# Kernel optimization log

Measured on AMD Instinct MI355X. Metric: run time of the kernel, lower is better.

The kernel has to match this reference:

```python
"""Hybrid streaming encoder (Hymba-style parallel head groups), one inference step over DEPTH layers.

Each layer (single mixer sub-layer):
  shift, scale, gate = split(SiLU(c) @ W_ada + b_ada)
  h = RMSNorm(x) * (1 + scale) + shift
  [q|k|v|z_att|u_ssm|z_ssm|u_pool|z_pool] = h @ W_in          (one combined input projection)
  y_att  = chunk-band attention (own chunk + 8 previous chunks, clipped relative-position bias)
  y_ssm  = S5 complex-diagonal SSM (ZOH, associative scan) -> Re(C h) + D u -> GELU -> GLU
  y_pool = multi-scale trailing mean pooling (2/4/8/16) minus token, per-group linear, per-channel scale
  x = x + gate * (concat_b[RMSNorm_b(y_b) * SiLU(z_b)] @ W_out)
final RMSNorm.

Inputs: x_prompt (BATCH, SEQ, D_MODEL), x_sample (DEC_BATCH, DEC_SEQ, D_MODEL),
  c_prompt (BATCH, D_MODEL), c_sample (DEC_BATCH, D_MODEL),
  cache_k, cache_v   (DEPTH, DEC_BATCH, min(PREV_ROWS, PAST_LEN), N_HEADS, HEAD_DIM)
  state_ssm_re, state_ssm_im (DEPTH, DEC_BATCH, SSM_GROUPS, SSM_STATE)
  state_pool         (DEPTH, DEC_BATCH, POOL_HIST, POOL_W)
  then weights stacked over DEPTH.
Cached frames are positions 0..PAST_LEN-1, sample frames PAST_LEN..PAST_LEN+DEC_SEQ-1.

Returns (y_prompt (BATCH, SEQ, D_MODEL), y_sample (DEC_BATCH, DEC_SEQ, D_MODEL),
  new_k_prompt, new_v_prompt         (DEPTH, BATCH, min(PREV_ROWS, SEQ), N_HEADS, HEAD_DIM)
  new_ssm_re_prompt, new_ssm_im_prompt (DEPTH, BATCH, SSM_GROUPS, SSM_STATE)
  new_pool_prompt                    (DEPTH, BATCH, POOL_HIST, POOL_W)
  new_k_sample, new_v_sample         (DEPTH, DEC_BATCH, DEC_SEQ, N_HEADS, HEAD_DIM)
  new_ssm_re_sample, new_ssm_im_sample (DEPTH, DEC_BATCH, SSM_GROUPS, SSM_STATE)
  new_pool_sample                    (DEPTH, DEC_BATCH, POOL_HIST, POOL_W))
"""
import numpy as np
import jax
import jax.numpy as jnp
from jax import lax

D_MODEL = 2048
BATCH = 8
SEQ = 4096
DEPTH = 4
DEC_BATCH = 32
DEC_SEQ = 64
PAST_LEN = 1024

CHUNK = 64
MIX_W = D_MODEL
ATT_W = MIX_W // 2
SSM_W = MIX_W // 4
POOL_W = MIX_W - ATT_W - SSM_W
N_HEADS = 16
HEAD_DIM = ATT_W // N_HEADS
N_PREV_CHUNKS = 8
PREV_ROWS = N_PREV_CHUNKS * CHUNK
BAND_ROWS = PREV_ROWS + CHUNK
REL_CLIP = 256
SSM_GC = 16
SSM_GROUPS = SSM_W // SSM_GC
SSM_STATE = 64
DT_MIN = 1e-3
DT_MAX = 1e-1
POOL_WINDOWS = (2, 4, 8, 16)
POOL_GROUP_W = POOL_W // len(POOL_WINDOWS)
POOL_HIST = max(POOL_WINDOWS) - 1
IN_COLS = 4 * ATT_W + 2 * SSM_W + 2 * POOL_W
IN_SPLITS = (ATT_W, 2 * ATT_W, 3 * ATT_W, 4 * ATT_W, 4 * ATT_W + SSM_W,
             4 * ATT_W + 2 * SSM_W, 4 * ATT_W + 2 * SSM_W + POOL_W)
EPS = 1e-6
NEG_INF = -1e30


def rmsnorm(x, g):
    xf = x.astype(jnp.float32)
    y = xf * lax.rsqrt(jnp.mean(xf * xf, axis=-1, keepdims=True) + EPS)
    return y.astype(x.dtype) * g


def chunk_band_attention(q, k, v, hist_k, hist_v, start_pos, rel_bias):
    B, L, H, Dh = q.shape
    W = hist_k.shape[1]
    n_chunks = -(-L // CHUNK)
    tail = n_chunks * CHUNK - L
    lead = PREV_ROWS - W
    end_pos = start_pos + L

    def extend(hist, new):
        return jnp.concatenate([jnp.zeros((B, lead, H, Dh), new.dtype), hist.astype(new.dtype), new,
                                jnp.zeros((B, tail, H, Dh), new.dtype)], axis=1)

    k_ext = extend(hist_k, k)
    v_ext = extend(hist_v, v)
    q_pad = jnp.pad(q, ((0, 0), (0, tail), (0, 0), (0, 0)))
    scale = HEAD_DIM ** -0.5

    def one_chunk(n):
        q0 = n * CHUNK
        qc = lax.dynamic_slice_in_dim(q_pad, q0, CHUNK, axis=1)
        kc = lax.dynamic_slice_in_dim(k_ext, q0, BAND_ROWS, axis=1)
        vc = lax.dynamic_slice_in_dim(v_ext, q0, BAND_ROWS, axis=1)
        q_pos = start_pos + q0 + jnp.arange(CHUNK)
        k_pos = start_pos - PREV_ROWS + q0 + jnp.arange(BAND_ROWS)
        q_ch = q_pos // CHUNK
        k_ch = k_pos // CHUNK
        mask = ((k_pos >= 0)[None, :] & (k_pos < end_pos)[None, :]
                & (k_ch[None, :] <= q_ch[:, None]) & (k_ch[None, :] >= q_ch[:, None] - N_PREV_CHUNKS))
        rel = jnp.clip(q_pos[:, None] - k_pos[None, :], -REL_CLIP, REL_CLIP) + REL_CLIP
        bias = rel_bias[:, rel].astype(jnp.float32)
        s = jnp.einsum('bqhd,bkhd->bhqk', qc, kc, preferred_element_type=jnp.float32) * scale + bias
        s = jnp.where(mask[None, None], s, NEG_INF)
        p = jax.nn.softmax(s, axis=-1).astype(vc.dtype)
        return jnp.einsum('bhqk,bkhd->bqhd', p, vc)

    out = lax.map(one_chunk, jnp.arange(n_chunks))
    out = jnp.moveaxis(out, 0, 1).reshape(B, n_chunks * CHUNK, H, Dh)
    return out[:, :L]


def _complex_affine_combine(e1, e2):
    a1r, a1i, b1r, b1i = e1
    a2r, a2i, b2r, b2i = e2
    ar = a2r * a1r - a2i * a1i
    ai = a2r * a1i + a2i * a1r
    br = a2r * b1r - a2i * b1i + b2r
    bi = a2r * b1i + a2i * b1r + b2i
    return ar, ai, br, bi


def s5_branch(u, h0_re, h0_im, a_re, a_im, log_dt, b_re, b_im, c_re, c_im, d_skip, w_glu, b_glu):
    f32 = jnp.float32
    Bsz, L, _ = u.shape
    uf = u.astype(f32).reshape(Bsz, L, SSM_GROUPS, SSM_GC)
    dt = jnp.exp(log_dt.astype(f32))[:, None]
    ar, ai = a_re.astype(f32), a_im.astype(f32)
    mag = jnp.exp(ar * dt)
    ang = ai * dt
    abar_r, abar_i = mag * jnp.cos(ang), mag * jnp.sin(ang)
    den = ar * ar + ai * ai
    nr, ni = abar_r - 1.0, abar_i
    coef_r = (nr * ar + ni * ai) / den
    coef_i = (ni * ar - nr * ai) / den
    br, bi = b_re.astype(f32), b_im.astype(f32)
    bbar_r = coef_r[..., None] * br - coef_i[..., None] * bi
    bbar_i = coef_r[..., None] * bi + coef_i[..., None] * br
    bu_r = jnp.einsum('blgc,gpc->blgp', uf, bbar_r)
    bu_i = jnp.einsum('blgc,gpc->blgp', uf, bbar_i)
    h0r, h0i = h0_re.astype(f32), h0_im.astype(f32)
    bu_r = bu_r.at[:, 0].add(abar_r * h0r - abar_i * h0i)
    bu_i = bu_i.at[:, 0].add(abar_r * h0i + abar_i * h0r)
    a_seq_r = jnp.broadcast_to(abar_r, (1, L, SSM_GROUPS, SSM_STATE))
    a_seq_i = jnp.broadcast_to(abar_i, (1, L, SSM_GROUPS, SSM_STATE))
    _, _, hr, hi = lax.associative_scan(_complex_affine_combine, (a_seq_r, a_seq_i, bu_r, bu_i), axis=1)
    y = (jnp.einsum('blgp,gcp->blgc', hr, c_re.astype(f32))
         - jnp.einsum('blgp,gcp->blgc', hi, c_im.astype(f32))
         + d_skip.astype(f32) * uf).reshape(Bsz, L, SSM_W)
    g = jax.nn.gelu(y)
    gl = g @ w_glu.astype(f32) + b_glu.astype(f32)
    out = gl[..., :SSM_W] * jax.nn.sigmoid(gl[..., SSM_W:])
    return out.astype(u.dtype), hr[:, -1], hi[:, -1]


def pool_mix(ext, first_pos, w_pool, pool_scale):
    f32 = jnp.float32
    B, E, _ = ext.shape
    L = E - POOL_HIST
    ef = ext.astype(f32)
    cs = jnp.concatenate([jnp.zeros((B, 1, POOL_W), f32), jnp.cumsum(ef, axis=1)], axis=1)
    pos = first_pos + POOL_HIST + jnp.arange(L)
    tok = ef[:, POOL_HIST:]
    outs = []
    for g, w in enumerate(POOL_WINDOWS):
        lo, hi = g * POOL_GROUP_W, (g + 1) * POOL_GROUP_W
        wsum = cs[:, POOL_HIST + 1:POOL_HIST + 1 + L, lo:hi] - cs[:, POOL_HIST + 1 - w:POOL_HIST + 1 - w + L, lo:hi]
        cnt = jnp.minimum(w, pos + 1).astype(f32)
        diff = wsum / cnt[None, :, None] - tok[..., lo:hi]
        outs.append(jnp.einsum('blc,cd->bld', diff, w_pool[g].astype(f32)))
    return (jnp.concatenate(outs, axis=-1) * pool_scale.astype(f32)).astype(ext.dtype)


def trunk_layer(x, c, hist_k, hist_v, h0_re, h0_im, pool_hist, start_pos,
                norm_g, w_ada, b_ada, w_in, rel_bias, a_re, a_im, log_dt, b_re, b_im, c_re, c_im,
                d_skip, w_glu, b_glu, w_pool, pool_scale, branch_g, w_out):
    B, L, _ = x.shape
    mod = jax.nn.silu(c) @ w_ada + b_ada
    shift, scale, gate = jnp.split(mod, 3, axis=-1)
    h = rmsnorm(x, norm_g) * (1.0 + scale[:, None]) + shift[:, None]
    proj = h @ w_in
    q, k, v, z_att, u_ssm, z_ssm, u_pool, z_pool = jnp.split(proj, IN_SPLITS, axis=-1)
    hd = (B, L, N_HEADS, HEAD_DIM)
    q, k, v = q.reshape(hd), k.reshape(hd), v.reshape(hd)
    y_att = chunk_band_attention(q, k, v, hist_k, hist_v, start_pos, rel_bias).reshape(B, L, ATT_W)
    y_ssm, hT_re, hT_im = s5_branch(u_ssm, h0_re, h0_im, a_re, a_im, log_dt, b_re, b_im,
                                    c_re, c_im, d_skip, w_glu, b_glu)
    pool_ext = jnp.concatenate([pool_hist.astype(u_pool.dtype), u_pool], axis=1)
    y_pool = pool_mix(pool_ext, start_pos - POOL_HIST, w_pool, pool_scale)
    g_att, g_ssm, g_pool = jnp.split(branch_g, (ATT_W, ATT_W + SSM_W))
    y = jnp.concatenate([rmsnorm(y_att, g_att) * jax.nn.silu(z_att),
                         rmsnorm(y_ssm, g_ssm) * jax.nn.silu(z_ssm),
                         rmsnorm(y_pool, g_pool) * jax.nn.silu(z_pool)], axis=-1)
    x = x + gate[:, None] * (y @ w_out)
    return x, k, v, hT_re, hT_im, pool_ext[:, -POOL_HIST:]


def setup_inputs(seed: int = 0) -> dict:
    key = jax.random.key(seed)
    ks = iter(jax.random.split(key, 40))
    f32 = jnp.float32

    def nrm(shape, s):
        return s * jax.random.normal(next(ks), shape, f32)

    att_hist = min(PREV_ROWS, PAST_LEN)
    n_idx = jnp.arange(SSM_STATE, dtype=f32)
    return {
        'x_prompt': nrm((BATCH, SEQ, D_MODEL), 1.0),
        'x_sample': nrm((DEC_BATCH, DEC_SEQ, D_MODEL), 1.0),
        'c_prompt': nrm((BATCH, D_MODEL), 1.0),
        'c_sample': nrm((DEC_BATCH, D_MODEL), 1.0),
        'cache_k': nrm((DEPTH, DEC_BATCH, att_hist, N_HEADS, HEAD_DIM), 1.0),
        'cache_v': nrm((DEPTH, DEC_BATCH, att_hist, N_HEADS, HEAD_DIM), 1.0),
        'state_ssm_re': nrm((DEPTH, DEC_BATCH, SSM_GROUPS, SSM_STATE), 0.1),
        'state_ssm_im': nrm((DEPTH, DEC_BATCH, SSM_GROUPS, SSM_STATE), 0.1),
        'state_pool': nrm((DEPTH, DEC_BATCH, POOL_HIST, POOL_W), 1.0),
        'norm_g': 1.0 + nrm((DEPTH, D_MODEL), 0.05),
        'w_ada': nrm((DEPTH, D_MODEL, 3 * D_MODEL), 0.5 * D_MODEL ** -0.5),
        'b_ada': nrm((DEPTH, 3 * D_MODEL), 0.02),
        'w_in': nrm((DEPTH, D_MODEL, IN_COLS), D_MODEL ** -0.5),
        'rel_bias': nrm((DEPTH, N_HEADS, 2 * REL_CLIP + 1), 0.5),
        'ssm_a_re': -0.5 + nrm((DEPTH, SSM_GROUPS, SSM_STATE), 0.01),
        'ssm_a_im': jnp.pi * n_idx + nrm((DEPTH, SSM_GROUPS, SSM_STATE), 0.01),
        'ssm_log_dt': jax.random.uniform(next(ks), (DEPTH, SSM_GROUPS), f32,
                                         minval=float(np.log(DT_MIN)), maxval=float(np.log(DT_MAX))),
        'ssm_b_re': nrm((DEPTH, SSM_GROUPS, SSM_STATE, SSM_GC), SSM_GC ** -0.5),
        'ssm_b_im': nrm((DEPTH, SSM_GROUPS, SSM_STATE, SSM_GC), SSM_GC ** -0.5),
        'ssm_c_re': nrm((DEPTH, SSM_GROUPS, SSM_GC, SSM_STATE), SSM_STATE ** -0.5),
        'ssm_c_im': nrm((DEPTH, SSM_GROUPS, SSM_GC, SSM_STATE), SSM_STATE ** -0.5),
        'ssm_d': nrm((DEPTH, SSM_GROUPS, SSM_GC), 0.5),
        'w_glu': nrm((DEPTH, SSM_W, 2 * SSM_W), SSM_W ** -0.5),
        'b_glu': nrm((DEPTH, 2 * SSM_W), 0.02),
        'w_pool': nrm((DEPTH, len(POOL_WINDOWS), POOL_GROUP_W, POOL_GROUP_W), POOL_GROUP_W ** -0.5),
        'pool_scale': 1.0 + nrm((DEPTH, POOL_W), 0.1),
        'branch_norm_g': 1.0 + nrm((DEPTH, MIX_W), 0.05),
        'w_out': nrm((DEPTH, MIX_W, D_MODEL), MIX_W ** -0.5),
        'final_norm_g': 1.0 + nrm((D_MODEL,), 0.05),
    }


def reference(x_prompt, x_sample, c_prompt, c_sample, cache_k, cache_v, state_ssm_re, state_ssm_im,
              state_pool, norm_g, w_ada, b_ada, w_in, rel_bias, ssm_a_re, ssm_a_im, ssm_log_dt,
              ssm_b_re, ssm_b_im, ssm_c_re, ssm_c_im, ssm_d, w_glu, b_glu, w_pool, pool_scale,
              branch_norm_g, w_out, final_norm_g):
    Bp, Lp, _ = x_prompt.shape
    keep = min(PREV_ROWS, Lp)
    hk0 = jnp.zeros((Bp, 0, N_HEADS, HEAD_DIM), x_prompt.dtype)
    h00 = jnp.zeros((Bp, SSM_GROUPS, SSM_STATE), jnp.float32)
    ph0 = jnp.zeros((Bp, POOL_HIST, POOL_W), x_prompt.dtype)
    xp, xs = x_prompt, x_sample
    kp_l, vp_l, srp_l, sip_l, pp_l = [], [], [], [], []
    ks_l, vs_l, srs_l, sis_l, ps_l = [], [], [], [], []
    for l in range(DEPTH):
        lw = (norm_g[l], w_ada[l], b_ada[l], w_in[l], rel_bias[l], ssm_a_re[l], ssm_a_im[l],
              ssm_log_dt[l], ssm_b_re[l], ssm_b_im[l], ssm_c_re[l], ssm_c_im[l], ssm_d[l],
              w_glu[l], b_glu[l], w_pool[l], pool_scale[l], branch_norm_g[l], w_out[l])
        xp, k_p, v_p, sr_p, si_p, pool_p = trunk_layer(xp, c_prompt, hk0, hk0, h00, h00, ph0, 0, *lw)
        kp_l.append(k_p[:, Lp - keep:])
        vp_l.append(v_p[:, Lp - keep:])
        srp_l.append(sr_p)
        sip_l.append(si_p)
        pp_l.append(pool_p)
        xs, k_s, v_s, sr_s, si_s, pool_s = trunk_layer(xs, c_sample, cache_k[l], cache_v[l], state_ssm_re[l],
                                                       state_ssm_im[l], state_pool[l], PAST_LEN, *lw)
        ks_l.append(k_s)
        vs_l.append(v_s)
        srs_l.append(sr_s)
        sis_l.append(si_s)
        ps_l.append(pool_s)
    y_prompt = rmsnorm(xp, final_norm_g)
    y_sample = rmsnorm(xs, final_norm_g)
    return (y_prompt, y_sample,
            jnp.stack(kp_l), jnp.stack(vp_l), jnp.stack(srp_l), jnp.stack(sip_l), jnp.stack(pp_l),
            jnp.stack(ks_l), jnp.stack(vs_l), jnp.stack(srs_l), jnp.stack(sis_l), jnp.stack(ps_l))
```

## Files before the change

### kernel.hip

```cpp
#include <hip/hip_runtime.h>
#include <cstdio>
#include <cstdint>
namespace pg8 {
#define PG8_LAS __attribute__((address_space(3)))
typedef unsigned short bf16_t;
typedef short bf16x8 __attribute__((ext_vector_type(8)));
typedef float f32x4 __attribute__((ext_vector_type(4)));
typedef unsigned u32x4 __attribute__((ext_vector_type(4)));
constexpr int BM = 256, BK = 64, HALF = 128, HTB = HALF * BK * 2  , STAGE_BYTES = 8 * HTB, NXCD = 8, WGM = 8;

__host__ __device__ __forceinline__ int lds_byte(int r, int c) { const int st = (r >> 4) * 2 + (c >> 5), rr = r & 15, cc = c & 31, ob = rr * 64 + cc * 2; return st * 1024 + (ob ^ (((ob >> 9) & 1) << 5)); }
__host__ __device__ __forceinline__ void stage_rc(int b, int& R, int& C) { const int st = b / 1024, sb = b % 1024, swz = sb ^ (((sb >> 9) & 1) << 5); R = (st >> 1) * 16 + swz / 64; C = (st & 1) * 32 + (swz % 64) / 2; }
__host__ __device__ __forceinline__ int perm32(int rho) { const int n = rho >> 4, i = rho & 15; return 8 * (i >> 2) + 4 * n + (i & 3); }

struct Unit { int pm, pn; };
struct Gemm { const bf16_t* A; const bf16_t* Bt; int M, N, K; };

struct StaticOrder {
    int nM, nN, nwg, G, c;
    __host__ __device__ void init(int M, int N, int G_, int c_) { nM = M / BM; nN = N / BM; nwg = nM * nN; G = G_; c = c_; }
    __host__ __device__ bool next(int i, Unit& u) const {
        const long L = (long)i * G + c; if (L >= nwg) return false;
        int wgid = (int)L; { const int q = nwg / NXCD, r = nwg % NXCD, xcd = wgid % NXCD, off = wgid / NXCD; wgid = (xcd < r ? xcd * (q + 1) : r * (q + 1) + (xcd - r) * q) + off; }
        const int nig = WGM * nN, gid = wgid / nig, fm = gid * WGM, gsz = (nM - fm) < WGM ? (nM - fm) : WGM;
        u.pm = fm + ((wgid % nig) % gsz); u.pn = (wgid % nig) / gsz; return true;
    }
    __device__ __forceinline__ void a_ready(const Unit&) const {}
    __device__ __forceinline__ void done(const Unit&) const {}
};

__device__ __forceinline__ unsigned cvt_pk_bf16(float lo, float hi) { unsigned r; asm volatile("v_cvt_pk_bf16_f32 %0, %1, %2" : "=v"(r) : "v"(lo), "v"(hi)); return r; }
typedef float f32x2 __attribute__((ext_vector_type(2)));
struct EpiProj {
    static constexpr bool PERM = true, AFTER_DRAIN = false;
    bf16_t* O; float* kp; float* vp; float* ks; float* vs;
    __device__ __forceinline__ void operator()(const f32x4 (&acc)[2][2][4][2], const Unit& u, int wr, int wc, int fr, int fq) const {
        const int lrow0 = wr * 64 + fr, col0 = u.pn * BM + wc * 32 + 8 * fq;
        float* fo = nullptr;
        const bool isk = (u.pn >= 4 && u.pn < 8), isv = (u.pn >= 8 && u.pn < 12);
        if (isk || isv) {
            if (u.pm >= 128) fo = (isk ? ks : vs) + (size_t)(u.pm - 128) * 256 * 1024;
            else if ((u.pm & 15) >= 14) fo = (isk ? kp : vp) + ((size_t)(u.pm >> 4) * 512 + (size_t)((u.pm & 15) - 14) * 256) * 1024;
        }
        const int fcol0 = (u.pn & 3) * 256 + wc * 32 + 8 * fq;
#pragma unroll
        for (int ai = 0; ai < 2; ++ai)
#pragma unroll
            for (int m = 0; m < 4; ++m) { const int lr = lrow0 + ai * HALF + m * 16; bf16_t* rowp = O + (size_t)(u.pm * BM + lr) * 6144 + col0;
#pragma unroll
                for (int bj = 0; bj < 2; ++bj) { const f32x4 v0 = acc[ai][bj][m][0], v1 = acc[ai][bj][m][1];
                    u32x4 w; w.x = cvt_pk_bf16(v0[0], v0[1]); w.y = cvt_pk_bf16(v0[2], v0[3]); w.z = cvt_pk_bf16(v1[0], v1[1]); w.w = cvt_pk_bf16(v1[2], v1[3]);
                    *(u32x4*)(rowp + bj * HALF) = w; } }
        if (fo) {
            float* fb = fo + (size_t)lrow0 * 1024 + fcol0;
#pragma unroll
            for (int ai = 0; ai < 2; ++ai)
#pragma unroll
                for (int m = 0; m < 4; ++m)
#pragma unroll
                    for (int bj = 0; bj < 2; ++bj) { float* fp = fb + (ai * HALF + m * 16) * 1024 + bj * HALF; *(f32x4*)fp = acc[ai][bj][m][0]; *(f32x4*)(fp + 4) = acc[ai][bj][m][1]; }
        }
    }
};
struct EpiRes {
    static constexpr bool PERM = false, AFTER_DRAIN = false;
    const float* xin_p; const float* xin_s; float* xout; const float* gate;
    __device__ __forceinline__ void operator()(const f32x4 (&acc)[2][2][4][2], const Unit& u, int wr, int wc, int fr, int fq) const {
        const int col0 = u.pn * BM + wc * 32 + 4 * fq;
#pragma unroll
        for (int ai = 0; ai < 2; ++ai) {
            const int brow = (u.pm < 128) ? (u.pm >> 4) : (8 + (u.pm - 128) * 4 + 2 * ai + wr);
            f32x4 gv[2][2];
#pragma unroll
            for (int bj = 0; bj < 2; ++bj)
#pragma unroll
                for (int n = 0; n < 2; ++n) gv[bj][n] = *(const f32x4*)(gate + (size_t)brow * 6144 + col0 + bj * HALF + n * 16);
#pragma unroll
            for (int m = 0; m < 4; ++m) { const int r = u.pm * BM + ai * HALF + wr * 64 + m * 16 + fr;
                const float* xi = (u.pm < 128) ? (xin_p + (size_t)r * 2048) : (xin_s + (size_t)(r - 32768) * 2048); float* xo = xout + (size_t)r * 2048;
#pragma unroll
                for (int bj = 0; bj < 2; ++bj)
#pragma unroll
                    for (int n = 0; n < 2; ++n) { const f32x4 xv = *(const f32x4*)(xi + col0 + bj * HALF + n * 16); *(f32x4*)(xo + col0 + bj * HALF + n * 16) = xv + gv[bj][n] * acc[ai][bj][m][n]; }
                asm volatile("" ::: "memory"); }
        }
    }
};

template <class Epi, class Sched, bool ALIGN_EPI = false, bool SP2 = false>
__device__ __forceinline__ void gemm_phase(PG8_LAS unsigned char* lds, const Gemm g, const Sched& S, const Epi& E) {
    int tid_ = threadIdx.x; asm volatile("" : "+v"(tid_));
    const int tid = tid_, wid = __builtin_amdgcn_readfirstlane(tid >> 6), lane = tid & 63, wr = wid >> 2, wc = wid & 3, fr = lane & 15, fq = lane >> 4;
    const int K = g.K, nt = K / BK;
    unsigned voffA[2], voffB[2];
#pragma unroll
    for (int i = 0; i < 2; ++i) { int R, C; stage_rc(tid * 16 + i * 8192, R, C); const int Rb = Epi::PERM ? ((R & ~31) + perm32(R & 31)) : R;
        voffA[i] = (unsigned)(R * K + C) * 2u; voffB[i] = (unsigned)(Rb * K + C) * 2u; }
    const size_t kstep = (size_t)(BK * 2);
    const size_t hstep = (size_t)HALF * K * 2;
    const size_t tstep = 2 * hstep;
    const unsigned ldsw = (unsigned)wid * 1024u;
    const int aoff = lds_byte(wr * 64 + fr, fq * 8), boff = lds_byte(wc * 32 + fr, fq * 8);
#define PG8_SA(b, h) (((b) * 2 + (h)) * HTB)
#define PG8_SB(b, h) ((4 + (b) * 2 + (h)) * HTB)
#define PG8_STAGE(bufoff, gbase, voff) do { _Pragma("unroll") for (int _i = 0; _i < 2; ++_i) \
        __builtin_amdgcn_global_load_lds((const unsigned*)((const char*)(gbase) + (voff)[_i]), (PG8_LAS unsigned*)(lds + (bufoff) + ldsw + _i * 8192), 16, 0, 0); } while (0)
#define PG8_LDA(dst, b, h) do { _Pragma("unroll") for (int m = 0; m < 4; ++m) _Pragma("unroll") for (int k = 0; k < 2; ++k) dst[m][k] = *(const PG8_LAS bf16x8*)(lds + PG8_SA(b, h) + aoff + m * 2048 + k * 1024); } while (0)
#define PG8_LDB(dst, b, h) do { _Pragma("unroll") for (int n = 0; n < 2; ++n) _Pragma("unroll") for (int k = 0; k < 2; ++k) dst[n][k] = *(const PG8_LAS bf16x8*)(lds + PG8_SB(b, h) + boff + n * 2048 + k * 1024); } while (0)
#define PG8_MMA(ai, bj, At, Bt) do { __builtin_amdgcn_s_setprio(1); _Pragma("unroll") for (int m = 0; m < 4; ++m) _Pragma("unroll") for (int n = 0; n < 2; ++n) _Pragma("unroll") for (int k = 0; k < 2; ++k) \
        acc[ai][bj][m][n] = __builtin_amdgcn_mfma_f32_16x16x32_bf16(Bt[n][k], At[m][k], acc[ai][bj][m][n], 0, 0, 0); __builtin_amdgcn_s_setprio(0); } while (0)
#define PG8_WAIT_V(n) asm volatile("s_waitcnt vmcnt(" #n ")" ::: "memory")
#define PG8_WAIT_L(n) asm volatile("s_waitcnt lgkmcnt(" #n ")" ::: "memory")
#define PG8_BAR __builtin_amdgcn_s_barrier()
#define PG8_SCHED __builtin_amdgcn_sched_barrier(0)
    Unit cur, nxt; int ui = 0;
    if (!S.next(0, cur)) return;
    f32x4 acc[2][2][4][2];
#pragma unroll
    for (int a = 0; a < 2; ++a)
#pragma unroll
        for (int b = 0; b < 2; ++b)
#pragma unroll
            for (int m = 0; m < 4; ++m)
#pragma unroll
                for (int n = 0; n < 2; ++n) acc[a][b][m][n] = (f32x4){0.f, 0.f, 0.f, 0.f};
    bf16x8 At[4][2], B0[2][2], B1[2][2];
    const char* cA = (const char*)g.A + (size_t)cur.pm * tstep; const char* cB = (const char*)g.Bt + (size_t)cur.pn * tstep;
    S.a_ready(cur);
    if constexpr (SP2) {
        PG8_STAGE(PG8_SB(0, 0), cB, voffB); PG8_STAGE(PG8_SB(0, 1), cB + hstep, voffB); PG8_STAGE(PG8_SA(0, 0), cA, voffA); PG8_STAGE(PG8_SA(0, 1), cA + hstep, voffA);
        if (wr == 1) PG8_BAR;
        PG8_WAIT_V(2); PG8_BAR;
        PG8_STAGE(PG8_SB(1, 0), cB + kstep, voffB); PG8_STAGE(PG8_SA(1, 0), cA + kstep, voffA); PG8_STAGE(PG8_SB(1, 1), cB + hstep + kstep, voffB);
        PG8_WAIT_V(6); PG8_BAR;
    } else {
        PG8_STAGE(PG8_SB(0, 0), cB, voffB); PG8_STAGE(PG8_SA(0, 0), cA, voffA); PG8_STAGE(PG8_SB(0, 1), cB + hstep, voffB); PG8_STAGE(PG8_SA(0, 1), cA + hstep, voffA);
        if (wr == 1) PG8_BAR;
        PG8_WAIT_V(4); PG8_BAR;
        PG8_STAGE(PG8_SB(1, 0), cB + kstep, voffB); PG8_STAGE(PG8_SA(1, 0), cA + kstep, voffA); PG8_STAGE(PG8_SB(1, 1), cB + hstep + kstep, voffB);
        PG8_WAIT_V(6); PG8_BAR;
    }
    for (;;) {
        const bool has_next = S.next(ui + 1, nxt);
        const char* nA = has_next ? (const char*)g.A + (size_t)nxt.pm * tstep : cA; const char* nB = has_next ? (const char*)g.Bt + (size_t)nxt.pn * tstep : cB;
        for (int t = 0; t < nt; t += 2) {
            const bool last = (t == nt - 2);
            const char* a1 = cA + (size_t)(t + 1) * kstep;
            const char* a2 = last ? nA : cA + (size_t)(t + 2) * kstep; const char* b2 = last ? nB : cB + (size_t)(t + 2) * kstep;
            const char* a3 = a2 + kstep; const char* b3 = b2 + kstep;
            if (last && has_next) S.a_ready(nxt);
            if constexpr (SP2) {
            PG8_LDB(B0, 0, 0); PG8_LDB(B1, 0, 1); PG8_SCHED; PG8_LDA(At, 0, 0); PG8_STAGE(PG8_SA(1, 1), a1 + hstep, voffA);
            PG8_WAIT_V(8); PG8_WAIT_L(0); PG8_BAR; PG8_MMA(0, 0, At, B0); PG8_MMA(0, 1, At, B1); PG8_BAR; PG8_SCHED;
            PG8_LDA(At, 0, 1); PG8_STAGE(PG8_SB(0, 0), b2, voffB); PG8_STAGE(PG8_SB(0, 1), b2 + hstep, voffB); PG8_STAGE(PG8_SA(0, 0), a2, voffA);
            PG8_WAIT_V(8); PG8_WAIT_L(0); PG8_BAR; PG8_MMA(1, 0, At, B0); PG8_MMA(1, 1, At, B1); PG8_BAR; PG8_SCHED;
            PG8_LDB(B0, 1, 0); PG8_LDB(B1, 1, 1); PG8_SCHED; PG8_LDA(At, 1, 0); PG8_STAGE(PG8_SA(0, 1), a2 + hstep, voffA);
            PG8_WAIT_V(8); PG8_WAIT_L(0); PG8_BAR; PG8_MMA(0, 0, At, B0); PG8_MMA(0, 1, At, B1); PG8_BAR; PG8_SCHED;
            PG8_LDA(At, 1, 1); PG8_STAGE(PG8_SB(1, 0), b3, voffB); PG8_STAGE(PG8_SB(1, 1), b3 + hstep, voffB); PG8_STAGE(PG8_SA(1, 0), a3, voffA);
            PG8_WAIT_V(8); PG8_WAIT_L(0); PG8_BAR; PG8_MMA(1, 0, At, B0); PG8_MMA(1, 1, At, B1); PG8_BAR; PG8_SCHED;
            } else {
            PG8_LDB(B0, 0, 0); PG8_SCHED; PG8_LDA(At, 0, 0); PG8_STAGE(PG8_SA(1, 1), a1 + hstep, voffA);
            PG8_WAIT_L(8); PG8_BAR; PG8_WAIT_L(0); PG8_MMA(0, 0, At, B0); PG8_BAR; PG8_SCHED;
            PG8_LDB(B1, 0, 1); PG8_STAGE(PG8_SB(0, 0), b2, voffB);
            PG8_BAR; PG8_WAIT_L(0); PG8_MMA(0, 1, At, B1); PG8_BAR;
            PG8_LDA(At, 0, 1); PG8_STAGE(PG8_SA(0, 0), a2, voffA);
            PG8_BAR; PG8_WAIT_L(0); PG8_MMA(1, 0, At, B0); PG8_BAR; PG8_SCHED;
            PG8_STAGE(PG8_SB(0, 1), b2 + hstep, voffB);
            PG8_WAIT_V(6); PG8_BAR; PG8_MMA(1, 1, At, B1); PG8_BAR;
            PG8_LDB(B0, 1, 0); PG8_SCHED; PG8_LDA(At, 1, 0); PG8_STAGE(PG8_SA(0, 1), a2 + hstep, voffA);
            PG8_WAIT_L(8); PG8_BAR; PG8_WAIT_L(0); PG8_MMA(0, 0, At, B0); PG8_BAR; PG8_SCHED;
            PG8_LDB(B1, 1, 1); PG8_STAGE(PG8_SB(1, 0), b3, voffB);
            PG8_BAR; PG8_WAIT_L(0); PG8_MMA(0, 1, At, B1); PG8_BAR;
            PG8_LDA(At, 1, 1); PG8_STAGE(PG8_SA(1, 0), a3, voffA);
            PG8_BAR; PG8_WAIT_L(0); PG8_MMA(1, 0, At, B0); PG8_BAR; PG8_SCHED;
            PG8_STAGE(PG8_SB(1, 1), b3 + hstep, voffB);
            PG8_WAIT_V(6); PG8_BAR; PG8_MMA(1, 1, At, B1); PG8_BAR;
            }
        }
        if constexpr (ALIGN_EPI) { if (wr == 0) PG8_BAR; }
        if constexpr (!Epi::AFTER_DRAIN) { E(acc, cur, wr, wc, fr, fq); S.done(cur); }
        if (!has_next) break;
#pragma unroll
        for (int a = 0; a < 2; ++a)
#pragma unroll
            for (int b = 0; b < 2; ++b)
#pragma unroll
                for (int m = 0; m < 4; ++m)
#pragma unroll
                    for (int n = 0; n < 2; ++n) acc[a][b][m][n] = (f32x4){0.f, 0.f, 0.f, 0.f};
        cur = nxt; cA = nA; cB = nB; ++ui;
        if constexpr (ALIGN_EPI) { if (wr == 1) PG8_BAR; }
    }
    PG8_WAIT_V(0);
    if constexpr (!ALIGN_EPI) { if (wr == 0) PG8_BAR; }
    PG8_BAR;
    if constexpr (Epi::AFTER_DRAIN) { E.fused(acc, cur, wr, wc, fr, fq, lds, wid, lane); S.done(cur); }
#undef PG8_SA
#undef PG8_SB
#undef PG8_STAGE
#undef PG8_LDA
#undef PG8_LDB
#undef PG8_MMA
#undef PG8_WAIT_V
#undef PG8_WAIT_L
#undef PG8_BAR
#undef PG8_SCHED
}
}
#define LAS __attribute__((address_space(3)))
#define XB_TMO      128
#define XB_XCNT(j)  (256  + 64 * (j))
#define XB_XSUB(j)  (1280 + 64 * (j))
#define XB_XGEN(j)  (2304 + 64 * (j))
#define XB_TOP      3328
#define XB_TOPGEN   3392
#define XCD_BAR_WORDS 3456
#define XB_SPIN_CAP (1u << 18)
#define LAS __attribute__((address_space(3)))

__device__ __forceinline__ unsigned xb_ld(unsigned* p)              { return __hip_atomic_load(p, __ATOMIC_RELAXED, __HIP_MEMORY_SCOPE_AGENT); }
__device__ __forceinline__ unsigned xb_add(unsigned* p, unsigned v) { return __hip_atomic_fetch_add(p, v, __ATOMIC_RELAXED, __HIP_MEMORY_SCOPE_AGENT); }
__device__ __forceinline__ unsigned xb_xcc_id() { return (unsigned)__builtin_amdgcn_s_getreg((3 << 11) | 20) & 0xFu; }
#define XB_SPIN(cond, bar) do { unsigned _sp = 0; while (cond) { __builtin_amdgcn_s_sleep(1); \
    if ((++_sp & 255u) == 0u) { if (xb_ld(&(bar)[XB_TMO])) break; if (_sp > XB_SPIN_CAP) { atomicAdd(&(bar)[XB_TMO], 1u); break; } } } } while (0)

struct XcdBarrier {
    unsigned* bar; unsigned x;
    volatile LAS unsigned* st;
};

__device__ __forceinline__ XcdBarrier xcd_barrier_post(unsigned* bar, volatile LAS unsigned* st) {
    XcdBarrier b; b.bar = bar; b.x = xb_xcc_id(); b.st = st;
    if (threadIdx.x == 0) (void)xb_add(&bar[XB_XCNT(b.x)], 1u);
    return b;
}
__device__ __forceinline__ void xcd_barrier_complete(unsigned* bar, unsigned x, unsigned& nloc, unsigned& nx) {
    const unsigned G = gridDim.x * gridDim.y * gridDim.z;
    unsigned sum, cnt, mine, sp = 0u;
    for (;;) {
        sum = 0u; cnt = 0u; mine = 0u;
#pragma unroll
        for (unsigned j = 0; j < 16; ++j) { const unsigned c = xb_ld(&bar[XB_XCNT(j)]); sum += c; cnt += (c > 0u) ? 1u : 0u; mine = (j == x) ? c : mine; }
        if (sum == G) break;
        __builtin_amdgcn_s_sleep(1);
        if ((++sp & 255u) == 0u) { if (xb_ld(&bar[XB_TMO])) break; if (sp > XB_SPIN_CAP) { atomicAdd(&bar[XB_TMO], 1u); break; } }
    }
    nloc = mine > 0u ? mine : 1u; nx = cnt > 0u ? cnt : 1u;
}

__device__ __forceinline__ void xcd_barrier(const XcdBarrier& b) {
    asm volatile("s_waitcnt vmcnt(0)" ::: "memory");
    __syncthreads();
    if (threadIdx.x == 0) {
        unsigned* bar = b.bar;
        __builtin_amdgcn_s_waitcnt(0);
        unsigned nloc = b.st[0], nx = b.st[1];
        if (nloc == 0u) { xcd_barrier_complete(bar, b.x, nloc, nx); b.st[0] = nloc; b.st[1] = nx; }
        const unsigned old = xb_add(&bar[XB_XSUB(b.x)], 1u);
        const unsigned gen = old / nloc;
        if (old + 1u == (gen + 1u) * nloc) {
            __builtin_amdgcn_fence(__ATOMIC_RELEASE, "agent");
            asm volatile("s_waitcnt vmcnt(0)" ::: "memory");
            const unsigned og = xb_add(&bar[XB_TOP], 1u);
            const unsigned tg = og / nx;
            if (og + 1u == (tg + 1u) * nx) xb_add(&bar[XB_TOPGEN], 1u);
            else XB_SPIN(xb_ld(&bar[XB_TOPGEN]) == tg, bar);
            __builtin_amdgcn_fence(__ATOMIC_ACQUIRE, "agent");
            xb_add(&bar[XB_XGEN(b.x)], 1u);
            asm volatile("s_waitcnt vmcnt(0)" ::: "memory");
        } else {
            XB_SPIN(xb_ld(&bar[XB_XGEN(b.x)]) == gen, bar);
            __builtin_amdgcn_fence(__ATOMIC_ACQUIRE, "agent");
            asm volatile("s_waitcnt vmcnt(0)" ::: "memory");
        }
    }
    __syncthreads();
}

constexpr int DM = 2048, NIN = 6144, MP = 32768, MS = 2048, MT = MP + MS, DEPTH = 4;
constexpr int NBP = 8, LP = 4096, NBS = 32, LSQ = 64;
constexpr int COL_Q = 0, COL_K = 1024, COL_V = 2048, COL_ZA = 3072, COL_US = 4096, COL_ZS = 4608, COL_UP = 5120, COL_ZP = 5632;
constexpr float EPSN = 1e-6f, LOG2E = 1.4426950408889634f;
constexpr size_t O_YP = 0, O_YS = O_YP + (size_t)MP * DM, O_KP = O_YS + (size_t)MS * DM, O_VP = O_KP + (size_t)DEPTH * NBP * 512 * 1024,
    O_SRP = O_VP + (size_t)DEPTH * NBP * 512 * 1024, O_SIP = O_SRP + (size_t)DEPTH * NBP * 2048, O_PP = O_SIP + (size_t)DEPTH * NBP * 2048,
    O_KS = O_PP + (size_t)DEPTH * NBP * 15 * 512, O_VS = O_KS + (size_t)DEPTH * NBS * 64 * 1024, O_SRS = O_VS + (size_t)DEPTH * NBS * 64 * 1024,
    O_SIS = O_SRS + (size_t)DEPTH * NBS * 2048, O_PS = O_SIS + (size_t)DEPTH * NBS * 2048, O_END = O_PS + (size_t)DEPTH * NBS * 15 * 512;
enum { I_XP = 0, I_XS, I_CP, I_CS, I_CK, I_CV, I_SRE, I_SIM, I_SPOOL, I_NORMG, I_WADA, I_BADA, I_WIN, I_RELB, I_AR, I_AI, I_LDT, I_BR, I_BI, I_CR, I_CI, I_SD, I_WGLU, I_BGLU,
       I_WPOOL, I_PSCALE, I_BNG, I_WOUT, I_FNG, N_IN };
constexpr size_t MiB = 1u << 20;
constexpr size_t WS_CTL = 0, WS_MOD = 1 * MiB, ZERO_BYTES = 5 * MiB, WS_SSMP = 5 * MiB, SSMP_LAYER = 512 * 1024, WS_WGLU = 7 * MiB, WS_WPOOL = 11 * MiB, WS_SLOC = 12 * MiB,
    WS_WOUT = 20 * MiB, WS_WIN = 52 * MiB, WS_HY = 148 * MiB, WS_PROJ = 284 * MiB, WS_KC = 692 * MiB, WS_VC = 820 * MiB, WS_END = 948 * MiB;
constexpr size_t SSMP_ABAR = 0, SSMP_ABAR64 = 16384, SSMP_BF = 32768, SSMP_CF = 32768 + 131072;
constexpr int CW_BAR = 4096, CW_Q = 16384;
constexpr int LDS_BYTES = 147456, MISC_OFF = LDS_BYTES - 64;
constexpr int NPH = 2 + 5 * DEPTH;

#define GAS __attribute__((address_space(1)))
typedef unsigned short bf16;
typedef unsigned v4u __attribute__((ext_vector_type(4)));
typedef unsigned v2u __attribute__((ext_vector_type(2)));
typedef float f32x4 __attribute__((ext_vector_type(4)));
typedef float f32x16 __attribute__((ext_vector_type(16)));
typedef short bf16x8 __attribute__((ext_vector_type(8)));
typedef short s16x4 __attribute__((ext_vector_type(4)));
typedef float f32x2_t __attribute__((ext_vector_type(2)));
typedef __bf16 bf16x2_t __attribute__((ext_vector_type(2)));
#define DI __device__ __forceinline__
DI unsigned pk2(float lo, float hi) { f32x2_t v = {lo, hi}; bf16x2_t b = __builtin_convertvector(v, bf16x2_t); return __builtin_bit_cast(unsigned, b); }
DI float bflo(unsigned u) { return __uint_as_float(u << 16); }
DI float bfhi(unsigned u) { return __uint_as_float(u & 0xffff0000u); }
DI float ex2(float x) { return __builtin_amdgcn_exp2f(x); }
DI float rcpf_(float x) { return __builtin_amdgcn_rcpf(x); }
DI float silu_f(float z) { return z * rcpf_(1.f + ex2(-LOG2E * z)); }
DI float sigm_f(float z) { return rcpf_(1.f + ex2(-LOG2E * z)); }
DI float gelu_tanh_f(float x) { const float t = x + 0.044715f * x * x * x; return x * rcpf_(1.f + ex2(-(1.5957691216057308f * LOG2E) * t)); }
DI float xh_max(float v) { auto rr = __builtin_amdgcn_permlane32_swap(__float_as_uint(v), __float_as_uint(v), false, false); return fmaxf(__uint_as_float(rr[0]), __uint_as_float(rr[1])); }
DI float xh_sum(float v) { auto rr = __builtin_amdgcn_permlane32_swap(__float_as_uint(v), __float_as_uint(v), false, false); return __uint_as_float(rr[0]) + __uint_as_float(rr[1]); }
DI float wave_sum(float v) {
#pragma unroll
    for (int o = 1; o < 64; o <<= 1) v += __shfl_xor(v, o);
    return v; }
DI f32x16 mfma32(bf16x8 a, bf16x8 b, f32x16 c) { return __builtin_amdgcn_mfma_f32_32x32x16_bf16(a, b, c, 0, 0, 0); }
DI f32x4 mfma16(bf16x8 a, bf16x8 b, f32x4 c) { return __builtin_amdgcn_mfma_f32_16x16x32_bf16(a, b, c, 0, 0, 0); }
typedef short v4i16_t __attribute__((ext_vector_type(4)));
DI s16x4 lds_tr(LAS const unsigned char* p) { return __builtin_bit_cast(s16x4, __builtin_amdgcn_ds_read_tr16_b64_v4i16((LAS v4i16_t*)p)); }
DI bf16x8 zero8() { return (bf16x8){0, 0, 0, 0, 0, 0, 0, 0}; }
DI bf16x8 ld8(const bf16* p) { return *(const bf16x8*)p; }
DI void unpack8(v4u w, float (&f)[8]) { f[0] = bflo(w.x); f[1] = bfhi(w.x); f[2] = bflo(w.y); f[3] = bfhi(w.y); f[4] = bflo(w.z); f[5] = bfhi(w.z); f[6] = bflo(w.w); f[7] = bfhi(w.w); }

struct Args { const float* in[N_IN]; float* out; unsigned char* ws; int ph_lo, ph_hi; };
static_assert(sizeof(Args) == (N_IN + 2) * 8 + 8, "Args has no padding");

DI int otid() { int t = threadIdx.x; asm volatile("" : "+v"(t)); return t; }
struct Ctx {
    const float* const* in; float* out; unsigned char* ws; LAS unsigned char* lds;
    int tid, lane, wave, G, bid;
    bf16* HY; bf16* PROJ; bf16* KC; bf16* VC; bf16* WIN; bf16* WOUT; float* MOD; unsigned* ctl;
};

DI void fresh(Ctx& C) { C.tid = otid(); C.lane = C.tid & 63; C.wave = __builtin_amdgcn_readfirstlane(C.tid >> 6); }
DI void p0_mod_unit(const Ctx& C0, int u) {
    Ctx C = C0; fresh(C);
    const int l = u / 96, rem = u % 96, cb = rem >> 3, ke = rem & 7, k0 = ke * 256;
    LAS float* sc = (LAS float*)C.lds;
    for (int idx = C.tid; idx < 256 * 40; idx += 512) { const int r = idx >> 8, kk = idx & 255;
        const float cv = (r < 8) ? C.in[I_CP][r * DM + k0 + kk] : C.in[I_CS][(r - 8) * DM + k0 + kk]; sc[kk * 40 + r] = silu_f(cv); }
    __syncthreads();
    const int j = cb * 512 + C.tid;
    const float* W = C.in[I_WADA] + (size_t)l * DM * NIN + (size_t)k0 * NIN + j;
    float acc[40];
#pragma unroll
    for (int r = 0; r < 40; ++r) acc[r] = 0.f;
    for (int kk = 0; kk < 256; kk += 4) {
        float w[4];
#pragma unroll
        for (int q = 0; q < 4; ++q) w[q] = W[(size_t)(kk + q) * NIN];
#pragma unroll
        for (int q = 0; q < 4; ++q) { const LAS f32x4* s = (const LAS f32x4*)(sc + (kk + q) * 40);
#pragma unroll
            for (int t = 0; t < 10; ++t) { const f32x4 v = s[t]; acc[4 * t] += v.x * w[q]; acc[4 * t + 1] += v.y * w[q]; acc[4 * t + 2] += v.z * w[q]; acc[4 * t + 3] += v.w * w[q]; } }
    }
    float* M = (float*)(C.ws + WS_MOD) + (size_t)l * 40 * NIN + j;
    const float bias = (ke == 0) ? C.in[I_BADA][l * NIN + j] : 0.f;
#pragma unroll
    for (int r = 0; r < 40; ++r) unsafeAtomicAdd(M + (size_t)r * NIN, acc[r] + bias);
    __syncthreads();
}
DI void p0_transpose_item(const float* W, int K, int N, bf16* WT, LAS float* scr, int item, int lane) {
    const int nblk = N / 32, kb = item / nblk, nb = item % nblk, k0 = 64 * kb, n0 = 32 * nb;
#pragma unroll 8
    for (int i = 0; i < 32; ++i) { const int kk = 2 * i + (lane >> 5); scr[kk * 33 + (lane & 31)] = W[(size_t)(k0 + kk) * N + n0 + (lane & 31)]; }
    asm volatile("s_waitcnt lgkmcnt(0)" ::: "memory");
    const int c = lane & 7;
#pragma unroll
    for (int j = 0; j < 4; ++j) { const int n = (lane >> 3) + 8 * j; const LAS float* s = scr + (8 * c) * 33 + n;
        v4u o; o.x = pk2(s[0 * 33], s[1 * 33]); o.y = pk2(s[2 * 33], s[3 * 33]); o.z = pk2(s[4 * 33], s[5 * 33]); o.w = pk2(s[6 * 33], s[7 * 33]);
        *(v4u*)(WT + (size_t)(n0 + n) * K + k0 + 8 * c) = o; }
    asm volatile("s_waitcnt lgkmcnt(0)" ::: "memory");
}
DI void p0_ssm_params(const Ctx& C, int l, int g, int lane) {
    unsigned char* blk = C.ws + WS_SSMP + (size_t)l * SSMP_LAYER;
    const int gp = (l * 32 + g) * 64 + lane;
    const float dt = expf(C.in[I_LDT][l * 32 + g]);
    const float ar = C.in[I_AR][gp], ai = C.in[I_AI][gp];
    const float x = ar * dt, ang = ai * dt;
    float sn, cs; sincosf(ang, &sn, &cs);
    const float mag = expf(x), em1 = expm1f(x);
    const float abr = mag * cs, abi = mag * sn;
    float sh, ch; sincosf(0.5f * ang, &sh, &ch); (void)ch;
    const float nr = em1 * cs - 2.f * sh * sh, ni = abi;
    const float den = ar * ar + ai * ai;
    const float cr = (nr * ar + ni * ai) / den, ci = (ni * ar - nr * ai) / den;
    float* AB = (float*)(blk + SSMP_ABAR) + g * 128; AB[lane] = abr; AB[64 + lane] = abi;
    { float s64, c64; sincosf(64.f * ang, &s64, &c64); const float m64 = expf(64.f * x); float* A6 = (float*)(blk + SSMP_ABAR64) + g * 128; A6[lane] = m64 * c64; A6[64 + lane] = m64 * s64; }
    const float* br = C.in[I_BR] + (size_t)gp * 16; const float* bi = C.in[I_BI] + (size_t)gp * 16;
    float bbr[16], bbi[16];
#pragma unroll
    for (int c = 0; c < 16; ++c) { const float b_r = br[c], b_i = bi[c]; bbr[c] = cr * b_r - ci * b_i; bbi[c] = cr * b_i + ci * b_r; }
    v4u* BF = (v4u*)(blk + SSMP_BF) + (size_t)g * 4 * 64;
#pragma unroll
    for (int half = 0; half < 2; ++half) {
        v4u o; o.x = pk2(bbr[8 * half], bbr[8 * half + 1]); o.y = pk2(bbr[8 * half + 2], bbr[8 * half + 3]); o.z = pk2(bbr[8 * half + 4], bbr[8 * half + 5]); o.w = pk2(bbr[8 * half + 6], bbr[8 * half + 7]);
        BF[(0 + half) * 64 + lane] = o;
        o.x = pk2(bbi[8 * half], bbi[8 * half + 1]); o.y = pk2(bbi[8 * half + 2], bbi[8 * half + 3]); o.z = pk2(bbi[8 * half + 4], bbi[8 * half + 5]); o.w = pk2(bbi[8 * half + 6], bbi[8 * half + 7]);
        BF[(2 + half) * 64 + lane] = o; }
    v4u* CF = (v4u*)(blk + SSMP_CF) + (size_t)g * 4 * 64;
    const int c = lane & 15, kq = lane >> 4;
    const float* crp = C.in[I_CR] + ((size_t)(l * 32 + g) * 16 + c) * 64; const float* cip = C.in[I_CI] + ((size_t)(l * 32 + g) * 16 + c) * 64;
#pragma unroll
    for (int kap = 0; kap < 4; ++kap) { const int p0 = 16 * kap + 4 * kq;
        v4u o; o.x = pk2(crp[p0], -cip[p0]); o.y = pk2(crp[p0 + 1], -cip[p0 + 1]); o.z = pk2(crp[p0 + 2], -cip[p0 + 2]); o.w = pk2(crp[p0 + 3], -cip[p0 + 3]);
        CF[kap * 64 + lane] = o; }
}
DI void p0_prologue(const Ctx& C0) {
    for (int u = C0.bid; u < 384; u += C0.G) p0_mod_unit(C0, u);
    __syncthreads();
    Ctx C = C0; fresh(C);
    const int gw = C.bid * 8 + C.wave, NGW = C.G * 8, lane = C.lane;
    LAS float* scr = (LAS float*)(C.lds + C.wave * 16384);
    constexpr int I_IN = (DM / 64) * (NIN / 32), I_OUT = (DM / 64) * (DM / 32);
    for (int it = gw; it < DEPTH * (I_IN + I_OUT); it += NGW) {
        const int l = it / (I_IN + I_OUT), r = it % (I_IN + I_OUT);
        if (r < I_IN) p0_transpose_item(C.in[I_WIN] + (size_t)l * DM * NIN, DM, NIN, C.WIN + (size_t)l * NIN * DM, scr, r, lane);
        else p0_transpose_item(C.in[I_WOUT] + (size_t)l * DM * DM, DM, DM, C.WOUT + (size_t)l * DM * DM, scr, r - I_IN, lane);
    }
    for (int it = gw; it < DEPTH * 1024; it += NGW) { const int l = it >> 10, ct = (it >> 5) & 31, kap = it & 31;
        const float* w = C.in[I_WGLU] + (size_t)l * 512 * 1024 + (size_t)(16 * kap + 8 * (lane >> 5)) * 1024 + 32 * ct + (lane & 31);
        v4u o; o.x = pk2(w[0], w[1024]); o.y = pk2(w[2048], w[3072]); o.z = pk2(w[4096], w[5120]); o.w = pk2(w[6144], w[7168]);
        ((v4u*)(C.ws + WS_WGLU))[(size_t)it * 64 + lane] = o; }
    for (int it = gw; it < DEPTH * 128; it += NGW) { const int lg = it >> 5, ct = (it >> 3) & 3, kap = it & 7;
        const float* w = C.in[I_WPOOL] + (size_t)lg * 128 * 128 + (size_t)(16 * kap + 8 * (lane >> 5)) * 128 + 32 * ct + (lane & 31);
        v4u o; o.x = pk2(w[0], w[128]); o.y = pk2(w[256], w[384]); o.z = pk2(w[512], w[640]); o.w = pk2(w[768], w[896]);
        ((v4u*)(C.ws + WS_WPOOL))[(size_t)it * 64 + lane] = o; }
    for (int it = gw; it < DEPTH * 32; it += NGW) p0_ssm_params(C, it >> 5, it & 31, lane);
    { const size_t n8 = (size_t)DEPTH * NBS * 512 * 1024 / 8; const size_t stride = (size_t)C.G * 512;
      for (size_t i = (size_t)C.bid * 512 + C.tid; i < 2 * n8; i += stride) { const bool isv = i >= n8; const size_t e = (isv ? i - n8 : i) * 8;
          const float* s = (isv ? C.in[I_CV] : C.in[I_CK]) + e; const f32x4 a = *(const f32x4*)s, b = *(const f32x4*)(s + 4);
          v4u o; o.x = pk2(a.x, a.y); o.y = pk2(a.z, a.w); o.z = pk2(b.x, b.y); o.w = pk2(b.z, b.w); *(v4u*)((isv ? C.VC : C.KC) + e) = o; } }
}

DI void norm_phase(const Ctx& C0, int l) {
    Ctx C = C0; fresh(C);
    const int gw = C.bid * 8 + C.wave, NGW = C.G * 8, lane = C.lane;
    const int rpw = (MT + NGW - 1) / NGW;
    const bool fin = (l == DEPTH);
    const float* gvec = fin ? C.in[I_FNG] : C.in[I_NORMG] + (size_t)l * DM;
    for (int i = 0; i < rpw; ++i) { const int m = gw * rpw + i; if (m >= MT) break;
        const float* xr = (l == 0) ? (m < MP ? C.in[I_XP] + (size_t)m * DM : C.in[I_XS] + (size_t)(m - MP) * DM) : C.out + (size_t)m * DM;
        const f32x4* x4 = (const f32x4*)xr + lane;
        f32x4 v[8]; float s = 0.f;
#pragma unroll
        for (int j = 0; j < 8; ++j) { v[j] = x4[64 * j]; s += (v[j].x * v[j].x + v[j].y * v[j].y) + (v[j].z * v[j].z + v[j].w * v[j].w); }
        const float rstd = rsqrtf(wave_sum(s) * (1.f / DM) + EPSN);
        if (fin) { f32x4* o4 = (f32x4*)(C.out + (size_t)m * DM) + lane;
#pragma unroll
            for (int j = 0; j < 8; ++j) { const f32x4 g = ((const f32x4*)gvec)[lane + 64 * j]; o4[64 * j] = v[j] * rstd * g; } }
        else { const int brow = (m < MP) ? (m >> 12) : 8 + ((m - MP) >> 6);
            const float* md = C.MOD + ((size_t)l * 40 + brow) * NIN;
            v2u* o8 = (v2u*)(C.HY + (size_t)m * DM) + lane;
#pragma unroll
            for (int j = 0; j < 8; ++j) { const f32x4 g = ((const f32x4*)gvec)[lane + 64 * j], sh = ((const f32x4*)md)[lane + 64 * j], sc = ((const f32x4*)(md + DM))[lane + 64 * j];
                const f32x4 h = v[j] * rstd * g * (sc + 1.f) + sh; v2u o; o.x = pk2(h.x, h.y); o.y = pk2(h.z, h.w); o8[64 * j] = o; } }
    }
}

constexpr int ROWP = 1040;
DI void branch_tail(const Ctx& C, int l, int row0, LAS unsigned char* ST, LAS float* ssq, LAS float* rstd_l, int zcol, int ycol) {
    if (C.tid < 64) { float t = 0.f;
#pragma unroll
        for (int w = 0; w < 8; ++w) t += ssq[w * 64 + C.tid];
        rstd_l[C.tid] = rsqrtf(t * (1.f / 512.f) + EPSN); }
    __syncthreads();
    const float* gb = C.in[I_BNG] + (size_t)l * DM + ycol;
#pragma unroll 2
    for (int it = 0; it < 8; ++it) { const int idx = C.tid + 512 * it, row = idx >> 6, ch = idx & 63;
        const v4u raw = *(const LAS v4u*)(ST + row * ROWP + ch * 16);
        const v4u zz = *(const v4u*)(C.PROJ + (size_t)(row0 + row) * NIN + zcol + ch * 8);
        const f32x4 g0 = *(const f32x4*)(gb + ch * 8), g1 = *(const f32x4*)(gb + ch * 8 + 4);
        float r[8], z[8]; unpack8(raw, r); unpack8(zz, z); const float rs = rstd_l[row];
        const float gg[8] = {g0.x, g0.y, g0.z, g0.w, g1.x, g1.y, g1.z, g1.w}; float o[8];
#pragma unroll
        for (int e = 0; e < 8; ++e) o[e] = r[e] * rs * gg[e] * silu_f(z[e]);
        v4u w; w.x = pk2(o[0], o[1]); w.y = pk2(o[2], o[3]); w.z = pk2(o[4], o[5]); w.w = pk2(o[6], o[7]);
        *(v4u*)(C.HY + (size_t)(row0 + row) * DM + ycol + ch * 8) = w; }
    __syncthreads();
}

struct SsmGroup { float ar, ai; bf16x8 bf[4]; };
DI void ssm_load_group(const Ctx& C, int l, int g, int lane, SsmGroup& S) {
    const unsigned char* blk = C.ws + WS_SSMP + (size_t)l * SSMP_LAYER;
    const float* AB = (const float*)(blk + SSMP_ABAR) + g * 128; S.ar = AB[lane]; S.ai = AB[64 + lane];
    const bf16x8* BF = (const bf16x8*)(blk + SSMP_BF) + (size_t)g * 4 * 64;
#pragma unroll
    for (int f = 0; f < 4; ++f) S.bf[f] = BF[f * 64 + lane];
}
DI void ssm_bu_block(const Ctx& C, const SsmGroup& S, int rowblk, int g, int lane, f32x16& dre, f32x16& dim) {
    const int i = lane & 31, kh = lane >> 5, ti = 4 * (i >> 3) + (i & 3); const bool act = ((i >> 2) & 1) == kh;
    const bf16* src = C.PROJ + (size_t)(rowblk + ti) * NIN + COL_US + 16 * g;
    bf16x8 a0 = ld8(src), a1 = ld8(src + 8);
    if (!act) { a0 = zero8(); a1 = zero8(); }
    const f32x16 z = {};
    dre = mfma32(a0, S.bf[0], z); dre = mfma32(a1, S.bf[1], dre);
    dim = mfma32(a0, S.bf[2], z); dim = mfma32(a1, S.bf[3], dim);
}
DI void ssm_local_unit(const Ctx& C0, int l, int u) {
    Ctx C = C0; fresh(C);
    const int lane = C.lane, row0 = (u >> 6) * LP + (u & 63) * 64;
    float* SL = (float*)(C.ws + WS_SLOC) + (size_t)u * 4096;
    for (int gi = 0; gi < 4; ++gi) { const int g = C.wave * 4 + gi;
        SsmGroup S; ssm_load_group(C, l, g, lane, S);
        float hr = 0.f, hi = 0.f;
        for (int blk = 0; blk < 4; ++blk) { f32x16 dre, dim; ssm_bu_block(C, S, row0 + 16 * blk, g, lane, dre, dim);
#pragma unroll
            for (int r = 0; r < 16; ++r) { const float nr = S.ar * hr - S.ai * hi + dre[r], ni = S.ar * hi + S.ai * hr + dim[r]; hr = nr; hi = ni; } }
        SL[g * 64 + lane] = hr; SL[2048 + g * 64 + lane] = hi; }
}
DI void ssm_main_unit(const Ctx& C0, int l, int u) {
    Ctx C = C0; fresh(C);
    const int lane = C.lane, wave = C.wave; const bool samp = u >= 512;
    const int b = samp ? u - 512 : (u >> 6), n = samp ? 0 : (u & 63), row0 = samp ? MP + 64 * b : b * LP + 64 * n;
    LAS unsigned char* GG = C.lds; LAS unsigned char* HT = C.lds + 64 * ROWP + wave * 4352;
    LAS float* ssq = (LAS float*)(C.lds + 64 * ROWP + 8 * 4352); LAS float* rstd_l = ssq + 512;
    const unsigned char* blk_p = C.ws + WS_SSMP + (size_t)l * SSMP_LAYER;
#pragma unroll 1
    for (int gi = 0; gi < 4; ++gi) { const int g = wave * 4 + gi;
        SsmGroup S; ssm_load_group(C, l, g, lane, S);
        bf16x8 cf[4]; { const bf16x8* CF = (const bf16x8*)(blk_p + SSMP_CF) + (size_t)g * 4 * 64;
#pragma unroll
            for (int k = 0; k < 4; ++k) cf[k] = CF[k * 64 + lane]; }
        const int t16 = lane & 15, kq = lane >> 4;
        const f32x4 dsk = *(const f32x4*)(C.in[I_SD] + (size_t)(l * 32 + g) * 16 + 4 * kq);
        float hr, hi;
        if (samp) { hr = C.in[I_SRE][((size_t)(l * NBS + b) * 32 + g) * 64 + lane]; hi = C.in[I_SIM][((size_t)(l * NBS + b) * 32 + g) * 64 + lane]; }
        else { const float* A6 = (const float*)(blk_p + SSMP_ABAR64) + g * 128; const float a6r = A6[lane], a6i = A6[64 + lane]; hr = 0.f; hi = 0.f;
            const float* SL = (const float*)(C.ws + WS_SLOC) + (size_t)(b * 64) * 4096 + g * 64 + lane;
            for (int j = 0; j < n; ++j) { const float sr = SL[(size_t)j * 4096], si = SL[(size_t)j * 4096 + 2048];
                const float nr = a6r * hr - a6i * hi + sr, ni = a6r * hi + a6i * hr + si; hr = nr; hi = ni; } }
#pragma unroll 1
        for (int blk = 0; blk < 4; ++blk) { f32x16 dre, dim; ssm_bu_block(C, S, row0 + 16 * blk, g, lane, dre, dim);
#pragma unroll
            for (int r = 0; r < 16; ++r) { const float nr = S.ar * hr - S.ai * hi + dre[r], ni = S.ar * hi + S.ai * hr + dim[r]; hr = nr; hi = ni;
                *(LAS unsigned*)(HT + r * 272 + lane * 4) = pk2(nr, ni); }
            f32x4 yt = {0.f, 0.f, 0.f, 0.f};
#pragma unroll
            for (int k = 0; k < 4; ++k) { const bf16x8 hb = *(const LAS bf16x8*)(HT + t16 * 272 + (32 * k + 8 * kq) * 2); yt = mfma16(cf[k], hb, yt); }
            const v2u uu = *(const v2u*)(C.PROJ + (size_t)(row0 + 16 * blk + t16) * NIN + COL_US + 16 * g + 4 * kq);
            const float y0 = gelu_tanh_f(yt[0] + dsk[0] * bflo(uu.x)), y1 = gelu_tanh_f(yt[1] + dsk[1] * bfhi(uu.x)), y2 = gelu_tanh_f(yt[2] + dsk[2] * bflo(uu.y)), y3 = gelu_tanh_f(yt[3] + dsk[3] * bfhi(uu.y));
            v2u o; o.x = pk2(y0, y1); o.y = pk2(y2, y3);
            *(LAS v2u*)(GG + (16 * blk + t16) * ROWP + (16 * g + 4 * kq) * 2) = o; }
        if (samp || n == 63) { float* ore = C.out + (samp ? O_SRS + ((size_t)(l * NBS + b) * 2048) : O_SRP + ((size_t)(l * NBP + b) * 2048)) + g * 64 + lane;
            float* oim = C.out + (samp ? O_SIS + ((size_t)(l * NBS + b) * 2048) : O_SIP + ((size_t)(l * NBP + b) * 2048)) + g * 64 + lane; *ore = hr; *oim = hi; }
    }
    __syncthreads();
    const int hi5 = lane >> 5, r32 = lane & 31;
    f32x16 acc[4][2];
#pragma unroll
    for (int c = 0; c < 4; ++c) { acc[c][0] = f32x16{}; acc[c][1] = f32x16{}; }
    const bf16x8* WG = (const bf16x8*)(C.ws + WS_WGLU) + (size_t)l * 1024 * 64 + lane;
#pragma unroll 2
    for (int kap = 0; kap < 32; ++kap) {
        bf16x8 af[4], bt[2];
#pragma unroll
        for (int c = 0; c < 4; ++c) { const int ct = (c < 2) ? (2 * wave + c) : (16 + 2 * wave + (c - 2)); af[c] = WG[(size_t)(ct * 32 + kap) * 64]; }
#pragma unroll
        for (int tt = 0; tt < 2; ++tt) bt[tt] = *(const LAS bf16x8*)(GG + (32 * tt + r32) * ROWP + (16 * kap + 8 * hi5) * 2);
#pragma unroll
        for (int c = 0; c < 4; ++c)
#pragma unroll
            for (int tt = 0; tt < 2; ++tt) acc[c][tt] = mfma32(af[c], bt[tt], acc[c][tt]);
    }
    const float* bg = C.in[I_BGLU] + (size_t)l * 1024;
    float sq[2] = {0.f, 0.f};
#pragma unroll
    for (int c = 0; c < 2; ++c)
#pragma unroll
        for (int rr = 0; rr < 4; ++rr) { const int ch0 = 64 * wave + 32 * c + 8 * rr + 4 * hi5; const f32x4 bv = *(const f32x4*)(bg + ch0), bgt = *(const f32x4*)(bg + 512 + ch0);
#pragma unroll
            for (int tt = 0; tt < 2; ++tt)
#pragma unroll
                for (int e = 0; e < 4; ++e) { const float o = (acc[c][tt][4 * rr + e] + bv[e]) * sigm_f(acc[2 + c][tt][4 * rr + e] + bgt[e]); acc[c][tt][4 * rr + e] = o; sq[tt] += o * o; } }
#pragma unroll
    for (int tt = 0; tt < 2; ++tt) { const float t = xh_sum(sq[tt]); if (hi5 == 0) ssq[wave * 64 + 32 * tt + r32] = t; }
    __syncthreads();
#pragma unroll
    for (int c = 0; c < 2; ++c)
#pragma unroll
        for (int rr = 0; rr < 4; ++rr) { const int ch0 = 64 * wave + 32 * c + 8 * rr + 4 * hi5;
#pragma unroll
            for (int tt = 0; tt < 2; ++tt) { v2u o; o.x = pk2(acc[c][tt][4 * rr], acc[c][tt][4 * rr + 1]); o.y = pk2(acc[c][tt][4 * rr + 2], acc[c][tt][4 * rr + 3]);
                *(LAS v2u*)(GG + (32 * tt + r32) * ROWP + ch0 * 2) = o; } }
    __syncthreads();
    branch_tail(C, l, row0, GG, ssq, rstd_l, COL_ZS, 1024);
}

DI void pool_unit(const Ctx& C0, int l, int u) {
    Ctx C = C0; fresh(C);
    const int lane = C.lane, wave = C.wave; const bool samp = u >= 512;
    const int b = samp ? u - 512 : (u >> 6), n = samp ? 0 : (u & 63), row0 = samp ? MP + 64 * b : b * LP + 64 * n;
    LAS unsigned char* DF = C.lds; LAS float* ssq = (LAS float*)(C.lds + 64 * ROWP); LAS float* rstd_l = ssq + 512;
    { const int gi = wave >> 1, w = 2 << gi, ch0 = 128 * gi + 8 * (lane & 15);
      const bool last = samp || n == 63;
      float* po = C.out + (samp ? O_PS + (size_t)(l * NBS + b) * 15 * 512 : O_PP + (size_t)(l * NBP + b) * 15 * 512);
      const float* sp = C.in[I_SPOOL] + (size_t)(l * NBS + b) * 15 * 512;
      for (int it = 0; it < 8; ++it) { const int t = (wave & 1) * 32 + 4 * it + (lane >> 4);
          float sum[8], tok[8];
#pragma unroll
          for (int e = 0; e < 8; ++e) sum[e] = 0.f;
          for (int j = 0; j < w; ++j) { const int rel = t - j; float v[8];
              if (rel >= 0 || (!samp && n > 0)) { unpack8(*(const v4u*)(C.PROJ + (size_t)(row0 + rel) * NIN + COL_UP + ch0), v); }
              else if (samp) { const float* s = sp + (size_t)(15 + rel) * 512 + ch0; const f32x4 a = *(const f32x4*)s, c4 = *(const f32x4*)(s + 4); v[0] = a.x; v[1] = a.y; v[2] = a.z; v[3] = a.w; v[4] = c4.x; v[5] = c4.y; v[6] = c4.z; v[7] = c4.w; }
              else {
#pragma unroll
                  for (int e = 0; e < 8; ++e) v[e] = 0.f; }
#pragma unroll
              for (int e = 0; e < 8; ++e) { sum[e] += v[e]; if (j == 0) tok[e] = v[e]; } }
          const int pos = 64 * n + t; const float cnt = samp ? (float)w : (float)((pos + 1 < w) ? pos + 1 : w), ic = 1.f / cnt;
          float d[8];
#pragma unroll
          for (int e = 0; e < 8; ++e) d[e] = sum[e] * ic - tok[e];
          v4u o; o.x = pk2(d[0], d[1]); o.y = pk2(d[2], d[3]); o.z = pk2(d[4], d[5]); o.w = pk2(d[6], d[7]);
          *(LAS v4u*)(DF + t * ROWP + ch0 * 2) = o;
          if (last && t >= 49) { float* p = po + (size_t)(t - 49) * 512 + ch0; *(f32x4*)p = (f32x4){tok[0], tok[1], tok[2], tok[3]}; *(f32x4*)(p + 4) = (f32x4){tok[4], tok[5], tok[6], tok[7]}; } } }
    __syncthreads();
    const int hi5 = lane >> 5, r32 = lane & 31, gi = wave >> 1;
    f32x16 acc[2][2];
#pragma unroll
    for (int c = 0; c < 2; ++c) { acc[c][0] = f32x16{}; acc[c][1] = f32x16{}; }
    const bf16x8* WP = (const bf16x8*)(C.ws + WS_WPOOL) + (size_t)((l * 4 + gi) * 32) * 64 + lane;
#pragma unroll
    for (int kap = 0; kap < 8; ++kap) { bf16x8 af[2], bt[2];
#pragma unroll
        for (int c = 0; c < 2; ++c) af[c] = WP[(size_t)((2 * (wave & 1) + c) * 8 + kap) * 64];
#pragma unroll
        for (int tt = 0; tt < 2; ++tt) bt[tt] = *(const LAS bf16x8*)(DF + (32 * tt + r32) * ROWP + (128 * gi + 16 * kap + 8 * hi5) * 2);
#pragma unroll
        for (int c = 0; c < 2; ++c)
#pragma unroll
            for (int tt = 0; tt < 2; ++tt) acc[c][tt] = mfma32(af[c], bt[tt], acc[c][tt]); }
    const float* ps = C.in[I_PSCALE] + (size_t)l * 512;
    float sq[2] = {0.f, 0.f};
#pragma unroll
    for (int c = 0; c < 2; ++c)
#pragma unroll
        for (int rr = 0; rr < 4; ++rr) { const int d0 = 128 * gi + 32 * (2 * (wave & 1) + c) + 8 * rr + 4 * hi5; const f32x4 sc = *(const f32x4*)(ps + d0);
#pragma unroll
            for (int tt = 0; tt < 2; ++tt)
#pragma unroll
                for (int e = 0; e < 4; ++e) { const float o = acc[c][tt][4 * rr + e] * sc[e]; acc[c][tt][4 * rr + e] = o; sq[tt] += o * o; } }
#pragma unroll
    for (int tt = 0; tt < 2; ++tt) { const float t = xh_sum(sq[tt]); if (hi5 == 0) ssq[wave * 64 + 32 * tt + r32] = t; }
    __syncthreads();
#pragma unroll
    for (int c = 0; c < 2; ++c)
#pragma unroll
        for (int rr = 0; rr < 4; ++rr) { const int d0 = 128 * gi + 32 * (2 * (wave & 1) + c) + 8 * rr + 4 * hi5;
#pragma unroll
            for (int tt = 0; tt < 2; ++tt) { v2u o; o.x = pk2(acc[c][tt][4 * rr], acc[c][tt][4 * rr + 1]); o.y = pk2(acc[c][tt][4 * rr + 2], acc[c][tt][4 * rr + 3]);
                *(LAS v2u*)(DF + (32 * tt + r32) * ROWP + d0 * 2) = o; } }
    __syncthreads();
    branch_tail(C, l, row0, DF, ssq, rstd_l, COL_ZP, 1536);
}

constexpr int ATT_WB = 10752;
DI void attn_unit(const Ctx& C0, int l, int u) {
    Ctx C = C0; fresh(C);
    const int lane = C.lane, wave = C.wave, r32 = lane & 31, hi = lane >> 5; const bool samp = u < 32;
    const int b = samp ? u : ((u - 32) & 7), n = samp ? 16 : 63 - ((u - 32) >> 3), rq0 = samp ? MP + 64 * b : b * LP + 64 * n;
    const int jstart = samp ? 0 : (n >= 8 ? 0 : 8 - n);
    LAS unsigned char* WL = C.lds + wave * ATT_WB; LAS float* TAB = (LAS float*)(WL + 9216);
    LAS float* ssq = (LAS float*)(C.lds + 8 * ATT_WB); LAS float* rstd_l = ssq + 512;
    const float c1 = 0.125f * LOG2E;
    float ssq_acc[2] = {0.f, 0.f};
    for (int hh = 0; hh < 2; ++hh) { const int h = 2 * wave + hh;
        { const float* rb = C.in[I_RELB] + (size_t)(l * 16 + h) * 513;
#pragma unroll
          for (int k = 0; k < 6; ++k) { const int y = lane + 64 * k; TAB[y] = rb[y < 64 ? 512 : 576 - y] * LOG2E; } }
        const float bconst = C.in[I_RELB][(size_t)(l * 16 + h) * 513 + 512] * LOG2E;
        const bf16* qp = C.PROJ + (size_t)(rq0 + r32) * NIN + COL_Q + h * 64 + 8 * hi;
        f32x16 O[2][2];
#pragma unroll
        for (int db = 0; db < 2; ++db) { O[db][0] = f32x16{}; O[db][1] = f32x16{}; }
        float mrun[2] = {-1e30f, -1e30f}, lrun[2] = {0.f, 0.f};
        for (int j = jstart; j < 9; ++j) {
            const bf16* kp; const bf16* vp; int pitch;
            if (samp && j < 8) { const size_t o = ((size_t)(l * NBS + b) * 512 + 64 * j) * 1024 + h * 64; kp = C.KC + o; vp = C.VC + o; pitch = 1024; }
            else { const size_t row = samp ? (size_t)rq0 : (size_t)(b * LP + 64 * (n - 8 + j)); kp = C.PROJ + row * NIN + COL_K + h * 64; vp = C.PROJ + row * NIN + COL_V + h * 64; pitch = NIN; }
            asm volatile("s_waitcnt lgkmcnt(0)" ::: "memory");
#pragma unroll
            for (int pc = 0; pc < 8; ++pc)
                __builtin_amdgcn_global_load_lds((const unsigned*)(vp + (size_t)(16 * (pc & 3) + (lane >> 2)) * pitch + (pc >> 2) * 32 + (lane & 3) * 8), (LAS unsigned*)(WL + pc * 1024), 16, 0, 0);
            f32x16 S[2][2];
#pragma unroll
            for (int kb = 0; kb < 2; ++kb) { S[kb][0] = f32x16{}; S[kb][1] = f32x16{}; }
#pragma unroll
            for (int k = 0; k < 4; ++k) { const bf16x8 q0 = ld8(qp + 16 * k), q1 = ld8(qp + (size_t)32 * NIN + 16 * k);
#pragma unroll
                for (int kb = 0; kb < 2; ++kb) { const bf16x8 kf = ld8(kp + (size_t)(32 * kb + r32) * pitch + 16 * k + 8 * hi);
                    S[kb][0] = mfma32(kf, q0, S[kb][0]); S[kb][1] = mfma32(kf, q1, S[kb][1]); } }
            bf16x8 pf[2][4];
            const int L0 = 64 * (8 - j);
#pragma unroll
            for (int qb = 0; qb < 2; ++qb) {
                __builtin_amdgcn_sched_barrier(0);
                float mx = -1e30f;
                if (j <= 3) {
#pragma unroll
                    for (int kb = 0; kb < 2; ++kb)
#pragma unroll
                        for (int r = 0; r < 16; ++r) { const float s = S[kb][qb][r] * c1 + bconst; S[kb][qb][r] = s; mx = fmaxf(mx, s); }
                } else {
                    const int ybase = 320 - L0 - (32 * qb + r32) + 4 * hi;
#pragma unroll
                    for (int kb = 0; kb < 2; ++kb)
#pragma unroll
                        for (int r = 0; r < 16; ++r) { const float s = S[kb][qb][r] * c1 + TAB[ybase + 32 * kb + 8 * (r >> 2) + (r & 3)]; S[kb][qb][r] = s; mx = fmaxf(mx, s); }
                }
                mx = xh_max(mx);
                const float mnew = fmaxf(mrun[qb], mx), alpha = ex2(mrun[qb] - mnew); mrun[qb] = mnew;
                float rs = 0.f;
#pragma unroll
                for (int kb = 0; kb < 2; ++kb)
#pragma unroll
                    for (int r = 0; r < 16; ++r) { const float p = ex2(S[kb][qb][r] - mnew); S[kb][qb][r] = p; rs += p; }
                lrun[qb] = lrun[qb] * alpha + rs;
#pragma unroll
                for (int db = 0; db < 2; ++db)
#pragma unroll
                    for (int r = 0; r < 16; ++r) O[db][qb][r] *= alpha;
#pragma unroll
                for (int ks = 0; ks < 4; ++ks) { const int kb = ks >> 1, s8 = 8 * (ks & 1); v4u w;
                    w.x = pk2(S[kb][qb][s8], S[kb][qb][s8 + 1]); w.y = pk2(S[kb][qb][s8 + 2], S[kb][qb][s8 + 3]); w.z = pk2(S[kb][qb][s8 + 4], S[kb][qb][s8 + 5]); w.w = pk2(S[kb][qb][s8 + 6], S[kb][qb][s8 + 7]);
                    pf[qb][ks] = __builtin_bit_cast(bf16x8, w); }
            }
            __builtin_amdgcn_sched_barrier(0);
            asm volatile("s_waitcnt vmcnt(0)" ::: "memory");
            LAS const unsigned char* vb = WL + (4 * hi + ((lane & 15) >> 2)) * 64 + ((lane >> 4) & 1) * 32 + (lane & 3) * 8;
#pragma unroll
            for (int ks = 0; ks < 4; ++ks)
#pragma unroll
                for (int db = 0; db < 2; ++db) { const s16x4 lo = lds_tr(vb + db * 4096 + ks * 1024), up = lds_tr(vb + db * 4096 + ks * 1024 + 512);
                    const bf16x8 vf = {lo[0], lo[1], lo[2], lo[3], up[0], up[1], up[2], up[3]};
                    O[db][0] = mfma32(vf, pf[0][ks], O[db][0]); O[db][1] = mfma32(vf, pf[1][ks], O[db][1]); }
        }
#pragma unroll
        for (int qb = 0; qb < 2; ++qb) { const float inv = 1.f / xh_sum(lrun[qb]); float sq = 0.f;
#pragma unroll
            for (int db = 0; db < 2; ++db)
#pragma unroll
                for (int rr = 0; rr < 4; ++rr) { float o[4];
#pragma unroll
                    for (int e = 0; e < 4; ++e) { o[e] = O[db][qb][4 * rr + e] * inv; sq += o[e] * o[e]; }
                    v2u w; w.x = pk2(o[0], o[1]); w.y = pk2(o[2], o[3]);
                    *(LAS v2u*)(WL + (32 * qb + r32) * 144 + (32 * db + 8 * rr + 4 * hi) * 2) = w; }
            ssq_acc[qb] += xh_sum(sq); }
#pragma unroll
        for (int it = 0; it < 8; ++it) { const int row = 8 * it + (lane >> 3), ch = lane & 7; const v4u v = *(const LAS v4u*)(WL + row * 144 + ch * 16);
            *(v4u*)(C.HY + (size_t)(rq0 + row) * DM + h * 64 + ch * 8) = v; }
    }
    if (hi == 0) { ssq[wave * 64 + r32] = ssq_acc[0]; ssq[wave * 64 + 32 + r32] = ssq_acc[1]; }
    asm volatile("s_waitcnt vmcnt(0)" ::: "memory");
    __syncthreads();
    if (C.tid < 64) { float t = 0.f;
#pragma unroll
        for (int w = 0; w < 8; ++w) t += ssq[w * 64 + C.tid];
        rstd_l[C.tid] = rsqrtf(t * (1.f / 1024.f) + EPSN); }
    __syncthreads();
    const float* gb = C.in[I_BNG] + (size_t)l * DM;
#pragma unroll 2
    for (int it = 0; it < 16; ++it) { const int idx = C.tid + 512 * it, row = idx >> 7, ch = idx & 127;
        bf16* yp = C.HY + (size_t)(rq0 + row) * DM + ch * 8;
        const v4u raw = *(const v4u*)yp; const v4u zz = *(const v4u*)(C.PROJ + (size_t)(rq0 + row) * NIN + COL_ZA + ch * 8);
        const f32x4 g0 = *(const f32x4*)(gb + ch * 8), g1 = *(const f32x4*)(gb + ch * 8 + 4);
        float r[8], z[8]; unpack8(raw, r); unpack8(zz, z); const float rs = rstd_l[row];
        const float gg[8] = {g0.x, g0.y, g0.z, g0.w, g1.x, g1.y, g1.z, g1.w}; float o[8];
#pragma unroll
        for (int e = 0; e < 8; ++e) o[e] = r[e] * rs * gg[e] * silu_f(z[e]);
        v4u w; w.x = pk2(o[0], o[1]); w.y = pk2(o[2], o[3]); w.z = pk2(o[4], o[5]); w.w = pk2(o[6], o[7]);
        *(v4u*)yp = w; }
    __syncthreads();
}

DI int q_next(const Ctx& C0, unsigned* ctr) {
    Ctx C = C0; fresh(C);
    LAS volatile int* slot = (LAS volatile int*)(C.lds + MISC_OFF + 32);
    if (C.tid == 0) *slot = (int)__hip_atomic_fetch_add(ctr, 1u, __ATOMIC_RELAXED, __HIP_MEMORY_SCOPE_AGENT);
    __syncthreads();
    const int v = *slot;
    __syncthreads();
    return v;
}

__global__ void __launch_bounds__(512, 2) hymba_fwd(Args args) {
    extern __shared__ __attribute__((aligned(16))) unsigned char lds_raw[];
    Ctx C; C.in = args.in; C.out = args.out; C.ws = args.ws; C.lds = (LAS unsigned char*)lds_raw;
    C.tid = threadIdx.x; C.lane = C.tid & 63; C.wave = __builtin_amdgcn_readfirstlane(C.tid >> 6); C.G = gridDim.x; C.bid = blockIdx.x;
    C.HY = (bf16*)(args.ws + WS_HY); C.PROJ = (bf16*)(args.ws + WS_PROJ); C.KC = (bf16*)(args.ws + WS_KC); C.VC = (bf16*)(args.ws + WS_VC);
    C.WIN = (bf16*)(args.ws + WS_WIN); C.WOUT = (bf16*)(args.ws + WS_WOUT); C.MOD = (float*)(args.ws + WS_MOD); C.ctl = (unsigned*)(args.ws + WS_CTL);
    if (C.tid < 16) ((LAS unsigned*)(C.lds + MISC_OFF))[C.tid] = 0u;
    __syncthreads();
    const int lo = args.ph_lo, hi = args.ph_hi;
    const bool multi = (hi - lo) > 1;
    XcdBarrier bar; bar.bar = C.ctl + CW_BAR; bar.x = 0; bar.st = nullptr;
    if (multi) bar = xcd_barrier_post(C.ctl + CW_BAR, (volatile LAS unsigned*)(C.lds + MISC_OFF));
#define IN(k) (lo <= (k) && (k) < hi)
#define SEAM(k) do { if (IN(k) && IN((k) + 1)) xcd_barrier(bar); } while (0)
    int ph = 0;
#ifndef PHM
#define PHM 0xff
#endif
    if ((PHM & 1) && IN(ph)) p0_prologue(C);
    SEAM(ph); ++ph;
    if ((PHM & 2) && IN(ph)) norm_phase(C, 0);
    SEAM(ph); ++ph;
    for (int l = 0; l < DEPTH; ++l) {
        if ((PHM & 4) && IN(ph)) {
            pg8::Gemm g{C.HY, C.WIN + (size_t)l * NIN * DM, MT, NIN, DM}; pg8::StaticOrder S; S.init(MT, NIN, C.G, C.bid);
            pg8::EpiProj E{C.PROJ, C.out + O_KP + (size_t)l * NBP * 512 * 1024, C.out + O_VP + (size_t)l * NBP * 512 * 1024, C.out + O_KS + (size_t)l * NBS * 64 * 1024, C.out + O_VS + (size_t)l * NBS * 64 * 1024};
            pg8::gemm_phase<pg8::EpiProj, pg8::StaticOrder, true, true>(C.lds, g, S, E);
        }
        SEAM(ph); ++ph;
        if ((PHM & 8) && IN(ph)) { for (int u = C.bid; u < 512; u += C.G) ssm_local_unit(C, l, u); }
        SEAM(ph); ++ph;
        if ((PHM & 0x70) && IN(ph)) {
            unsigned* ctr = C.ctl + CW_Q + 64 * 3 * l;
            if (PHM & 0x10) for (;;) { const int u = q_next(C, ctr); if (u >= 544) break; attn_unit(C, l, u); }
            if (PHM & 0x20) for (;;) { const int u = q_next(C, ctr + 64); if (u >= 544) break; ssm_main_unit(C, l, u); }
            if (PHM & 0x40) for (;;) { const int u = q_next(C, ctr + 128); if (u >= 544) break; pool_unit(C, l, u); }
        }
        SEAM(ph); ++ph;
        if ((PHM & 0x80) && IN(ph)) {
            pg8::Gemm g{C.HY, C.WOUT + (size_t)l * DM * DM, MT, DM, DM}; pg8::StaticOrder S; S.init(MT, DM, C.G, C.bid);
            pg8::EpiRes E{l == 0 ? C.in[I_XP] : C.out, l == 0 ? C.in[I_XS] : C.out + (size_t)MP * DM, C.out, C.MOD + (size_t)l * 40 * NIN + 2 * DM};
            pg8::gemm_phase<pg8::EpiRes, pg8::StaticOrder, true, true>(C.lds, g, S, E);
        }
        SEAM(ph); ++ph;
        if ((PHM & 2) && IN(ph)) norm_phase(C, l + 1);
        SEAM(ph); ++ph;
    }
#undef IN
#undef SEAM
}

#ifndef N_LAUNCH_MODE
#define N_LAUNCH_MODE 1
#endif
extern "C" void kernel_launch(void* const* d_in, const int* in_sizes, int n_in, void* d_out, int out_size, void* d_ws, size_t ws_size, hipStream_t stream) {
    static int grid = 0;
    if (grid == 0) {
        if (n_in != N_IN || (size_t)out_size != O_END || ws_size < WS_END) { fprintf(stderr, "kernel_launch: unexpected sizes n_in %d out %d ws %zu (need %zu)\n", n_in, out_size, ws_size, (size_t)WS_END); grid = -1; return; }
        int dev = 0, cus = 0, per_cu = 0;
        if (hipGetDevice(&dev) != hipSuccess || hipDeviceGetAttribute(&cus, hipDeviceAttributeMultiprocessorCount, dev) != hipSuccess) { grid = -1; return; }
        if (hipFuncSetAttribute((const void*)hymba_fwd, hipFuncAttributeMaxDynamicSharedMemorySize, LDS_BYTES) != hipSuccess) { fprintf(stderr, "kernel_launch: hipFuncSetAttribute failed\n"); grid = -1; return; }
        if (hipOccupancyMaxActiveBlocksPerMultiprocessor(&per_cu, (const void*)hymba_fwd, 512, LDS_BYTES) != hipSuccess || per_cu < 1) fprintf(stderr, "kernel_launch: occupancy query says %d\n", per_cu);
        (void)hipGetLastError();
        grid = cus;
    }
    if (grid < 0) return;
    (void)in_sizes;
    if (hipMemsetAsync((char*)d_ws + WS_CTL, 0, ZERO_BYTES, stream) != hipSuccess) return;
    Args a{};
    for (int i = 0; i < N_IN; ++i) a.in[i] = (const float*)d_in[i];
    a.out = (float*)d_out; a.ws = (unsigned char*)d_ws;
#if N_LAUNCH_MODE == 1
    a.ph_lo = 0; a.ph_hi = NPH;
    hipLaunchKernelGGL(hymba_fwd, dim3(grid), dim3(512), LDS_BYTES, stream, a);
#else
    for (int p = 0; p < NPH; ++p) { a.ph_lo = p; a.ph_hi = p + 1; hipLaunchKernelGGL(hymba_fwd, dim3(grid), dim3(512), LDS_BYTES, stream, a); }
#endif
}
```

Before: 8.309 ms.

## Split SSM carry into its own phase, prefetch SSM groups, restructure pool and attention

Adds a separate SSM carry phase, so each chunk no longer re-scans all earlier chunk states serially inside ssm_main_unit. Software-prefetches the next group's SSM weights and inputs, and restructures the GLU matmul to keep weights in registers while fusing the epilogue. Rewrites the pool branch as a templated per-window sliding sum and the attention unit as a double-buffered, per-head pipelined loop. Also adds REP macros that repeat phases for timing experiments. These are off by default, but the extra phase adds one more grid barrier per layer.

```diff
diff --git a/kernel.hip b/kernel.hip
--- a/kernel.hip
+++ b/kernel.hip
@@ -1,6 +1,7 @@
 #include <hip/hip_runtime.h>
 #include <cstdio>
 #include <cstdint>
+#include <type_traits>
 namespace pg8 {
 #define PG8_LAS __attribute__((address_space(3)))
 typedef unsigned short bf16_t;
@@ -277,6 +278,9 @@
     __syncthreads();
 }
 
+#ifndef REP
+#define REP 0
+#endif
 constexpr int DM = 2048, NIN = 6144, MP = 32768, MS = 2048, MT = MP + MS, DEPTH = 4;
 constexpr int NBP = 8, LP = 4096, NBS = 32, LSQ = 64;
 constexpr int COL_Q = 0, COL_K = 1024, COL_V = 2048, COL_ZA = 3072, COL_US = 4096, COL_ZS = 4608, COL_UP = 5120, COL_ZP = 5632;
@@ -293,7 +297,7 @@
 constexpr size_t SSMP_ABAR = 0, SSMP_ABAR64 = 16384, SSMP_BF = 32768, SSMP_CF = 32768 + 131072;
 constexpr int CW_BAR = 4096, CW_Q = 16384;
 constexpr int LDS_BYTES = 147456, MISC_OFF = LDS_BYTES - 64;
-constexpr int NPH = 2 + 5 * DEPTH;
+constexpr int NPH = 2 + 6 * DEPTH;
 
 #define GAS __attribute__((address_space(1)))
 typedef unsigned short bf16;
@@ -412,8 +416,8 @@
         v4u o; o.x = pk2(crp[p0], -cip[p0]); o.y = pk2(crp[p0 + 1], -cip[p0 + 1]); o.z = pk2(crp[p0 + 2], -cip[p0 + 2]); o.w = pk2(crp[p0 + 3], -cip[p0 + 3]);
         CF[kap * 64 + lane] = o; }
 }
-DI void p0_prologue(const Ctx& C0) {
-    for (int u = C0.bid; u < 384; u += C0.G) p0_mod_unit(C0, u);
+DI void p0_prologue(const Ctx& C0, bool with_mod) {
+    if (with_mod) for (int u = C0.bid; u < 384; u += C0.G) p0_mod_unit(C0, u);
     __syncthreads();
     Ctx C = C0; fresh(C);
     const int gw = C.bid * 8 + C.wave, NGW = C.G * 8, lane = C.lane;
@@ -494,11 +498,15 @@
 #pragma unroll
     for (int f = 0; f < 4; ++f) S.bf[f] = BF[f * 64 + lane];
 }
-DI void ssm_bu_block(const Ctx& C, const SsmGroup& S, int rowblk, int g, int lane, f32x16& dre, f32x16& dim) {
+struct SsmA { bf16x8 a0[4], a1[4]; };
+DI void ssm_load_a(const Ctx& C, int row0, int g, int lane, SsmA& A) {
     const int i = lane & 31, kh = lane >> 5, ti = 4 * (i >> 3) + (i & 3); const bool act = ((i >> 2) & 1) == kh;
-    const bf16* src = C.PROJ + (size_t)(rowblk + ti) * NIN + COL_US + 16 * g;
-    bf16x8 a0 = ld8(src), a1 = ld8(src + 8);
-    if (!act) { a0 = zero8(); a1 = zero8(); }
+    const bf16* src = C.PROJ + (size_t)(row0 + ti) * NIN + COL_US + 16 * g;
+#pragma unroll
+    for (int blk = 0; blk < 4; ++blk) { A.a0[blk] = ld8(src + (size_t)blk * 16 * NIN); A.a1[blk] = ld8(src + (size_t)blk * 16 * NIN + 8);
+        if (!act) { A.a0[blk] = zero8(); A.a1[blk] = zero8(); } }
+}
+DI void ssm_bu(const SsmGroup& S, const bf16x8 a0, const bf16x8 a1, f32x16& dre, f32x16& dim) {
     const f32x16 z = {};
     dre = mfma32(a0, S.bf[0], z); dre = mfma32(a1, S.bf[1], dre);
     dim = mfma32(a0, S.bf[2], z); dim = mfma32(a1, S.bf[3], dim);
@@ -507,13 +515,46 @@
     Ctx C = C0; fresh(C);
     const int lane = C.lane, row0 = (u >> 6) * LP + (u & 63) * 64;
     float* SL = (float*)(C.ws + WS_SLOC) + (size_t)u * 4096;
+    SsmGroup S; SsmA A; ssm_load_group(C, l, C.wave * 4, lane, S); ssm_load_a(C, row0, C.wave * 4, lane, A);
+#pragma unroll 1
     for (int gi = 0; gi < 4; ++gi) { const int g = C.wave * 4 + gi;
-        SsmGroup S; ssm_load_group(C, l, g, lane, S);
+        SsmGroup Sn; SsmA An; if (gi < 3) { ssm_load_group(C, l, g + 1, lane, Sn); ssm_load_a(C, row0, g + 1, lane, An); }
         float hr = 0.f, hi = 0.f;
-        for (int blk = 0; blk < 4; ++blk) { f32x16 dre, dim; ssm_bu_block(C, S, row0 + 16 * blk, g, lane, dre, dim);
+#pragma unroll
+        for (int blk = 0; blk < 4; ++blk) { f32x16 dre, dim; ssm_bu(S, A.a0[blk], A.a1[blk], dre, dim);
 #pragma unroll
             for (int r = 0; r < 16; ++r) { const float nr = S.ar * hr - S.ai * hi + dre[r], ni = S.ar * hi + S.ai * hr + dim[r]; hr = nr; hi = ni; } }
-        SL[g * 64 + lane] = hr; SL[2048 + g * 64 + lane] = hi; }
+        SL[g * 64 + lane] = hr; SL[2048 + g * 64 + lane] = hi;
+        if (gi < 3) { S = Sn; A = An; } }
+}
+DI void ssm_carry_phase(const Ctx& C0, int l) {
+    Ctx C = C0; fresh(C);
+    const int t = C.wave * C.G + C.bid; if (t >= 256) return;
+    const int b = t >> 5, g = t & 31, lane = C.lane;
+    const float* A6 = (const float*)(C.ws + WS_SSMP + (size_t)l * SSMP_LAYER + SSMP_ABAR64) + g * 128; const float a6r = A6[lane], a6i = A6[64 + lane];
+    float* SL = (float*)(C.ws + WS_SLOC) + (size_t)(b * 64) * 4096 + g * 64 + lane;
+    float hr = 0.f, hi = 0.f;
+#pragma unroll 1
+    for (int nb = 0; nb < 4; ++nb) { float sr[16], si[16];
+#pragma unroll
+        for (int i = 0; i < 16; ++i) { sr[i] = SL[(size_t)(16 * nb + i) * 4096]; si[i] = SL[(size_t)(16 * nb + i) * 4096 + 2048]; }
+#pragma unroll
+        for (int i = 0; i < 16; ++i) { SL[(size_t)(16 * nb + i) * 4096] = hr; SL[(size_t)(16 * nb + i) * 4096 + 2048] = hi;
+            const float nr = a6r * hr - a6i * hi + sr[i], ni = a6r * hi + a6i * hr + si[i]; hr = nr; hi = ni; } }
+}
+struct SsmPre { SsmGroup S; SsmA A; bf16x8 cf[4]; f32x4 dsk; v2u uu[4]; float hr, hi; };
+DI void ssm_prefetch(const Ctx& C, int l, int g, int row0, bool samp, int b, int n, int lane, SsmPre& P) {
+    const unsigned char* blk_p = C.ws + WS_SSMP + (size_t)l * SSMP_LAYER;
+    ssm_load_group(C, l, g, lane, P.S); ssm_load_a(C, row0, g, lane, P.A);
+    const bf16x8* CF = (const bf16x8*)(blk_p + SSMP_CF) + (size_t)g * 4 * 64;
+#pragma unroll
+    for (int k = 0; k < 4; ++k) P.cf[k] = CF[k * 64 + lane];
+    const int t16 = lane & 15, kq = lane >> 4;
+    P.dsk = *(const f32x4*)(C.in[I_SD] + (size_t)(l * 32 + g) * 16 + 4 * kq);
+#pragma unroll
+    for (int blk = 0; blk < 4; ++blk) P.uu[blk] = *(const v2u*)(C.PROJ + (size_t)(row0 + 16 * blk + t16) * NIN + COL_US + 16 * g + 4 * kq);
+    if (samp) { P.hr = C.in[I_SRE][((size_t)(l * NBS + b) * 32 + g) * 64 + lane]; P.hi = C.in[I_SIM][((size_t)(l * NBS + b) * 32 + g) * 64 + lane]; }
+    else { const float* SL = (const float*)(C.ws + WS_SLOC) + (size_t)(b * 64 + n) * 4096 + g * 64 + lane; P.hr = SL[0]; P.hi = SL[2048]; }
 }
 DI void ssm_main_unit(const Ctx& C0, int l, int u) {
     Ctx C = C0; fresh(C);
@@ -521,106 +562,100 @@
     const int b = samp ? u - 512 : (u >> 6), n = samp ? 0 : (u & 63), row0 = samp ? MP + 64 * b : b * LP + 64 * n;
     LAS unsigned char* GG = C.lds; LAS unsigned char* HT = C.lds + 64 * ROWP + wave * 4352;
     LAS float* ssq = (LAS float*)(C.lds + 64 * ROWP + 8 * 4352); LAS float* rstd_l = ssq + 512;
-    const unsigned char* blk_p = C.ws + WS_SSMP + (size_t)l * SSMP_LAYER;
+    { SsmPre P; ssm_prefetch(C, l, wave * 4, row0, samp, b, n, lane, P);
 #pragma unroll 1
-    for (int gi = 0; gi < 4; ++gi) { const int g = wave * 4 + gi;
-        SsmGroup S; ssm_load_group(C, l, g, lane, S);
-        bf16x8 cf[4]; { const bf16x8* CF = (const bf16x8*)(blk_p + SSMP_CF) + (size_t)g * 4 * 64;
-#pragma unroll
-            for (int k = 0; k < 4; ++k) cf[k] = CF[k * 64 + lane]; }
+      for (int gi = 0; gi < 4; ++gi) { const int g = wave * 4 + gi;
+        SsmPre Pn; if (gi < 3) ssm_prefetch(C, l, g + 1, row0, samp, b, n, lane, Pn);
         const int t16 = lane & 15, kq = lane >> 4;
-        const f32x4 dsk = *(const f32x4*)(C.in[I_SD] + (size_t)(l * 32 + g) * 16 + 4 * kq);
-        float hr, hi;
-        if (samp) { hr = C.in[I_SRE][((size_t)(l * NBS + b) * 32 + g) * 64 + lane]; hi = C.in[I_SIM][((size_t)(l * NBS + b) * 32 + g) * 64 + lane]; }
-        else { const float* A6 = (const float*)(blk_p + SSMP_ABAR64) + g * 128; const float a6r = A6[lane], a6i = A6[64 + lane]; hr = 0.f; hi = 0.f;
-            const float* SL = (const float*)(C.ws + WS_SLOC) + (size_t)(b * 64) * 4096 + g * 64 + lane;
-            for (int j = 0; j < n; ++j) { const float sr = SL[(size_t)j * 4096], si = SL[(size_t)j * 4096 + 2048];
-                const float nr = a6r * hr - a6i * hi + sr, ni = a6r * hi + a6i * hr + si; hr = nr; hi = ni; } }
-#pragma unroll 1
-        for (int blk = 0; blk < 4; ++blk) { f32x16 dre, dim; ssm_bu_block(C, S, row0 + 16 * blk, g, lane, dre, dim);
-#pragma unroll
-            for (int r = 0; r < 16; ++r) { const float nr = S.ar * hr - S.ai * hi + dre[r], ni = S.ar * hi + S.ai * hr + dim[r]; hr = nr; hi = ni;
+        float hr = P.hr, hi = P.hi;
+#pragma unroll
+        for (int blk = 0; blk < 4; ++blk) { f32x16 dre, dim; ssm_bu(P.S, P.A.a0[blk], P.A.a1[blk], dre, dim);
+#pragma unroll
+            for (int r = 0; r < 16; ++r) { const float nr = P.S.ar * hr - P.S.ai * hi + dre[r], ni = P.S.ar * hi + P.S.ai * hr + dim[r]; hr = nr; hi = ni;
                 *(LAS unsigned*)(HT + r * 272 + lane * 4) = pk2(nr, ni); }
             f32x4 yt = {0.f, 0.f, 0.f, 0.f};
 #pragma unroll
-            for (int k = 0; k < 4; ++k) { const bf16x8 hb = *(const LAS bf16x8*)(HT + t16 * 272 + (32 * k + 8 * kq) * 2); yt = mfma16(cf[k], hb, yt); }
-            const v2u uu = *(const v2u*)(C.PROJ + (size_t)(row0 + 16 * blk + t16) * NIN + COL_US + 16 * g + 4 * kq);
-            const float y0 = gelu_tanh_f(yt[0] + dsk[0] * bflo(uu.x)), y1 = gelu_tanh_f(yt[1] + dsk[1] * bfhi(uu.x)), y2 = gelu_tanh_f(yt[2] + dsk[2] * bflo(uu.y)), y3 = gelu_tanh_f(yt[3] + dsk[3] * bfhi(uu.y));
+            for (int k = 0; k < 4; ++k) { const bf16x8 hb = *(const LAS bf16x8*)(HT + t16 * 272 + (32 * k + 8 * kq) * 2); yt = mfma16(P.cf[k], hb, yt); }
+            const v2u uu = P.uu[blk];
+            const float y0 = gelu_tanh_f(yt[0] + P.dsk[0] * bflo(uu.x)), y1 = gelu_tanh_f(yt[1] + P.dsk[1] * bfhi(uu.x)), y2 = gelu_tanh_f(yt[2] + P.dsk[2] * bflo(uu.y)), y3 = gelu_tanh_f(yt[3] + P.dsk[3] * bfhi(uu.y));
             v2u o; o.x = pk2(y0, y1); o.y = pk2(y2, y3);
             *(LAS v2u*)(GG + (16 * blk + t16) * ROWP + (16 * g + 4 * kq) * 2) = o; }
         if (samp || n == 63) { float* ore = C.out + (samp ? O_SRS + ((size_t)(l * NBS + b) * 2048) : O_SRP + ((size_t)(l * NBP + b) * 2048)) + g * 64 + lane;
             float* oim = C.out + (samp ? O_SIS + ((size_t)(l * NBS + b) * 2048) : O_SIP + ((size_t)(l * NBP + b) * 2048)) + g * 64 + lane; *ore = hr; *oim = hi; }
-    }
+        if (gi < 3) P = Pn; } }
     __syncthreads();
     const int hi5 = lane >> 5, r32 = lane & 31;
-    f32x16 acc[4][2];
-#pragma unroll
-    for (int c = 0; c < 4; ++c) { acc[c][0] = f32x16{}; acc[c][1] = f32x16{}; }
     const bf16x8* WG = (const bf16x8*)(C.ws + WS_WGLU) + (size_t)l * 1024 * 64 + lane;
-#pragma unroll 2
-    for (int kap = 0; kap < 32; ++kap) {
-        bf16x8 af[4], bt[2];
-#pragma unroll
-        for (int c = 0; c < 4; ++c) { const int ct = (c < 2) ? (2 * wave + c) : (16 + 2 * wave + (c - 2)); af[c] = WG[(size_t)(ct * 32 + kap) * 64]; }
-#pragma unroll
-        for (int tt = 0; tt < 2; ++tt) bt[tt] = *(const LAS bf16x8*)(GG + (32 * tt + r32) * ROWP + (16 * kap + 8 * hi5) * 2);
-#pragma unroll
-        for (int c = 0; c < 4; ++c)
-#pragma unroll
-            for (int tt = 0; tt < 2; ++tt) acc[c][tt] = mfma32(af[c], bt[tt], acc[c][tt]);
-    }
     const float* bg = C.in[I_BGLU] + (size_t)l * 1024;
-    float sq[2] = {0.f, 0.f};
+    float sq[2] = {0.f, 0.f}; v2u ost[2][4][2];
+#pragma unroll
+    for (int c = 0; c < 2; ++c) {
+        const bf16x8* Wv = WG + (size_t)((2 * wave + c) * 32) * 64; const bf16x8* Wt = WG + (size_t)((16 + 2 * wave + c) * 32) * 64;
+        f32x16 av[2], ag[2]; av[0] = f32x16{}; av[1] = f32x16{}; ag[0] = f32x16{}; ag[1] = f32x16{};
+        bf16x8 rv[8], rg[8];
+#pragma unroll
+        for (int i = 0; i < 8; ++i) { rv[i] = Wv[(size_t)i * 64]; rg[i] = Wt[(size_t)i * 64]; }
+#pragma unroll 1
+        for (int k0 = 0; k0 < 32; k0 += 8) {
+#pragma unroll
+            for (int i = 0; i < 8; ++i) { const int kap = k0 + i;
+                const bf16x8 b0 = *(const LAS bf16x8*)(GG + r32 * ROWP + (16 * kap + 8 * hi5) * 2), b1 = *(const LAS bf16x8*)(GG + (32 + r32) * ROWP + (16 * kap + 8 * hi5) * 2);
+                av[0] = mfma32(rv[i], b0, av[0]); av[1] = mfma32(rv[i], b1, av[1]); ag[0] = mfma32(rg[i], b0, ag[0]); ag[1] = mfma32(rg[i], b1, ag[1]);
+                if (kap + 8 < 32) { rv[i] = Wv[(size_t)(kap + 8) * 64]; rg[i] = Wt[(size_t)(kap + 8) * 64]; } } }
+#pragma unroll
+        for (int rr = 0; rr < 4; ++rr) { const int ch0 = 64 * wave + 32 * c + 8 * rr + 4 * hi5; const f32x4 bv = *(const f32x4*)(bg + ch0), bgt = *(const f32x4*)(bg + 512 + ch0);
+#pragma unroll
+            for (int tt = 0; tt < 2; ++tt) { float o[4];
+#pragma unroll
+                for (int e = 0; e < 4; ++e) { o[e] = (av[tt][4 * rr + e] + bv[e]) * sigm_f(ag[tt][4 * rr + e] + bgt[e]); sq[tt] += o[e] * o[e]; }
+                ost[c][rr][tt].x = pk2(o[0], o[1]); ost[c][rr][tt].y = pk2(o[2], o[3]); } }
+    }
+#pragma unroll
+    for (int tt = 0; tt < 2; ++tt) { const float t = xh_sum(sq[tt]); if (hi5 == 0) ssq[wave * 64 + 32 * tt + r32] = t; }
+    __syncthreads();
 #pragma unroll
     for (int c = 0; c < 2; ++c)
 #pragma unroll
-        for (int rr = 0; rr < 4; ++rr) { const int ch0 = 64 * wave + 32 * c + 8 * rr + 4 * hi5; const f32x4 bv = *(const f32x4*)(bg + ch0), bgt = *(const f32x4*)(bg + 512 + ch0);
-#pragma unroll
-            for (int tt = 0; tt < 2; ++tt)
-#pragma unroll
-                for (int e = 0; e < 4; ++e) { const float o = (acc[c][tt][4 * rr + e] + bv[e]) * sigm_f(acc[2 + c][tt][4 * rr + e] + bgt[e]); acc[c][tt][4 * rr + e] = o; sq[tt] += o * o; } }
-#pragma unroll
-    for (int tt = 0; tt < 2; ++tt) { const float t = xh_sum(sq[tt]); if (hi5 == 0) ssq[wave * 64 + 32 * tt + r32] = t; }
-    __syncthreads();
-#pragma unroll
-    for (int c = 0; c < 2; ++c)
-#pragma unroll
         for (int rr = 0; rr < 4; ++rr) { const int ch0 = 64 * wave + 32 * c + 8 * rr + 4 * hi5;
 #pragma unroll
-            for (int tt = 0; tt < 2; ++tt) { v2u o; o.x = pk2(acc[c][tt][4 * rr], acc[c][tt][4 * rr + 1]); o.y = pk2(acc[c][tt][4 * rr + 2], acc[c][tt][4 * rr + 3]);
-                *(LAS v2u*)(GG + (32 * tt + r32) * ROWP + ch0 * 2) = o; } }
+            for (int tt = 0; tt < 2; ++tt) *(LAS v2u*)(GG + (32 * tt + r32) * ROWP + ch0 * 2) = ost[c][rr][tt]; }
     __syncthreads();
     branch_tail(C, l, row0, GG, ssq, rstd_l, COL_ZS, 1024);
 }
 
+template <int W> DI void pool_diff(const Ctx& C, int l, bool samp, int b, int n, int row0, int gi, int th, int lane, LAS unsigned char* DF) {
+    const int t0 = 32 * th + 8 * (lane >> 4), ch0 = 128 * gi + 8 * (lane & 15);
+    const float* sp = C.in[I_SPOOL] + (size_t)(l * NBS + b) * 15 * 512;
+    float x[W + 7][8];
+#pragma unroll
+    for (int i = 0; i < W + 7; ++i) { const int rel = t0 - (W - 1) + i;
+        if (rel >= 0 || (!samp && n > 0)) unpack8(*(const v4u*)(C.PROJ + (size_t)(row0 + rel) * NIN + COL_UP + ch0), x[i]);
+        else if (samp) { const float* s = sp + (size_t)(15 + rel) * 512 + ch0; const f32x4 a = *(const f32x4*)s, c4 = *(const f32x4*)(s + 4); x[i][0] = a.x; x[i][1] = a.y; x[i][2] = a.z; x[i][3] = a.w; x[i][4] = c4.x; x[i][5] = c4.y; x[i][6] = c4.z; x[i][7] = c4.w; }
+        else {
+#pragma unroll
+            for (int e = 0; e < 8; ++e) x[i][e] = 0.f; } }
+    const bool last = samp || n == 63;
+    float* po = C.out + (samp ? O_PS + (size_t)(l * NBS + b) * 15 * 512 : O_PP + (size_t)(l * NBP + b) * 15 * 512);
+#pragma unroll
+    for (int tt = 0; tt < 8; ++tt) { const int t = t0 + tt, pos = 64 * n + t; float d[8];
+        const float cnt = samp ? (float)W : (float)((pos + 1 < W) ? pos + 1 : W), ic = 1.f / cnt;
+#pragma unroll
+        for (int e = 0; e < 8; ++e) { float s = 0.f;
+#pragma unroll
+            for (int j = 0; j < W; ++j) s += x[tt + j][e];
+            d[e] = s * ic - x[tt + W - 1][e]; }
+        v4u o; o.x = pk2(d[0], d[1]); o.y = pk2(d[2], d[3]); o.z = pk2(d[4], d[5]); o.w = pk2(d[6], d[7]);
+        *(LAS v4u*)(DF + t * ROWP + ch0 * 2) = o;
+        if (last && t >= 49) { float* p = po + (size_t)(t - 49) * 512 + ch0; *(f32x4*)p = (f32x4){x[tt + W - 1][0], x[tt + W - 1][1], x[tt + W - 1][2], x[tt + W - 1][3]}; *(f32x4*)(p + 4) = (f32x4){x[tt + W - 1][4], x[tt + W - 1][5], x[tt + W - 1][6], x[tt + W - 1][7]}; } }
+}
 DI void pool_unit(const Ctx& C0, int l, int u) {
     Ctx C = C0; fresh(C);
     const int lane = C.lane, wave = C.wave; const bool samp = u >= 512;
     const int b = samp ? u - 512 : (u >> 6), n = samp ? 0 : (u & 63), row0 = samp ? MP + 64 * b : b * LP + 64 * n;
     LAS unsigned char* DF = C.lds; LAS float* ssq = (LAS float*)(C.lds + 64 * ROWP); LAS float* rstd_l = ssq + 512;
-    { const int gi = wave >> 1, w = 2 << gi, ch0 = 128 * gi + 8 * (lane & 15);
-      const bool last = samp || n == 63;
-      float* po = C.out + (samp ? O_PS + (size_t)(l * NBS + b) * 15 * 512 : O_PP + (size_t)(l * NBP + b) * 15 * 512);
-      const float* sp = C.in[I_SPOOL] + (size_t)(l * NBS + b) * 15 * 512;
-      for (int it = 0; it < 8; ++it) { const int t = (wave & 1) * 32 + 4 * it + (lane >> 4);
-          float sum[8], tok[8];
-#pragma unroll
-          for (int e = 0; e < 8; ++e) sum[e] = 0.f;
-          for (int j = 0; j < w; ++j) { const int rel = t - j; float v[8];
-              if (rel >= 0 || (!samp && n > 0)) { unpack8(*(const v4u*)(C.PROJ + (size_t)(row0 + rel) * NIN + COL_UP + ch0), v); }
-              else if (samp) { const float* s = sp + (size_t)(15 + rel) * 512 + ch0; const f32x4 a = *(const f32x4*)s, c4 = *(const f32x4*)(s + 4); v[0] = a.x; v[1] = a.y; v[2] = a.z; v[3] = a.w; v[4] = c4.x; v[5] = c4.y; v[6] = c4.z; v[7] = c4.w; }
-              else {
-#pragma unroll
-                  for (int e = 0; e < 8; ++e) v[e] = 0.f; }
-#pragma unroll
-              for (int e = 0; e < 8; ++e) { sum[e] += v[e]; if (j == 0) tok[e] = v[e]; } }
-          const int pos = 64 * n + t; const float cnt = samp ? (float)w : (float)((pos + 1 < w) ? pos + 1 : w), ic = 1.f / cnt;
-          float d[8];
-#pragma unroll
-          for (int e = 0; e < 8; ++e) d[e] = sum[e] * ic - tok[e];
-          v4u o; o.x = pk2(d[0], d[1]); o.y = pk2(d[2], d[3]); o.z = pk2(d[4], d[5]); o.w = pk2(d[6], d[7]);
-          *(LAS v4u*)(DF + t * ROWP + ch0 * 2) = o;
-          if (last && t >= 49) { float* p = po + (size_t)(t - 49) * 512 + ch0; *(f32x4*)p = (f32x4){tok[0], tok[1], tok[2], tok[3]}; *(f32x4*)(p + 4) = (f32x4){tok[4], tok[5], tok[6], tok[7]}; } } }
+    { const int gi = wave >> 1, th = wave & 1;
+      if (gi == 0) pool_diff<2>(C, l, samp, b, n, row0, 0, th, lane, DF); else if (gi == 1) pool_diff<4>(C, l, samp, b, n, row0, 1, th, lane, DF);
+      else if (gi == 2) pool_diff<8>(C, l, samp, b, n, row0, 2, th, lane, DF); else pool_diff<16>(C, l, samp, b, n, row0, 3, th, lane, DF); }
     __syncthreads();
     const int hi5 = lane >> 5, r32 = lane & 31, gi = wave >> 1;
     f32x16 acc[2][2];
@@ -661,108 +696,131 @@
     branch_tail(C, l, row0, DF, ssq, rstd_l, COL_ZP, 1536);
 }
 
-constexpr int ATT_WB = 10752;
+constexpr int AT_STG = 65536, AT_TAB = 2 * AT_STG, AT_SSQ = AT_TAB + 2 * 4 * 384 * 4, AT_RSTD = AT_SSQ + 8 * 32 * 4;
 DI void attn_unit(const Ctx& C0, int l, int u) {
     Ctx C = C0; fresh(C);
-    const int lane = C.lane, wave = C.wave, r32 = lane & 31, hi = lane >> 5; const bool samp = u < 32;
+    const int lane = C.lane, wave = C.wave, r32 = lane & 31, hi = lane >> 5, hd = wave >> 1, qh = wave & 1; const bool samp = u < 32;
     const int b = samp ? u : ((u - 32) & 7), n = samp ? 16 : 63 - ((u - 32) >> 3), rq0 = samp ? MP + 64 * b : b * LP + 64 * n;
-    const int jstart = samp ? 0 : (n >= 8 ? 0 : 8 - n);
-    LAS unsigned char* WL = C.lds + wave * ATT_WB; LAS float* TAB = (LAS float*)(WL + 9216);
-    LAS float* ssq = (LAS float*)(C.lds + 8 * ATT_WB); LAS float* rstd_l = ssq + 512;
+    const int jstart = samp ? 0 : (n >= 8 ? 0 : 8 - n), nt = 9 - jstart, nsteps = 4 * nt;
+    LAS unsigned char* KV = C.lds + hd * 16384;
+    LAS float* TAB = (LAS float*)(C.lds + AT_TAB) + hd * 384;
+    LAS float* ssq = (LAS float*)(C.lds + AT_SSQ); LAS float* rstd_l = (LAS float*)(C.lds + AT_RSTD);
     const float c1 = 0.125f * LOG2E;
-    float ssq_acc[2] = {0.f, 0.f};
-    for (int hh = 0; hh < 2; ++hh) { const int h = 2 * wave + hh;
-        { const float* rb = C.in[I_RELB] + (size_t)(l * 16 + h) * 513;
-#pragma unroll
-          for (int k = 0; k < 6; ++k) { const int y = lane + 64 * k; TAB[y] = rb[y < 64 ? 512 : 576 - y] * LOG2E; } }
-        const float bconst = C.in[I_RELB][(size_t)(l * 16 + h) * 513 + 512] * LOG2E;
-        const bf16* qp = C.PROJ + (size_t)(rq0 + r32) * NIN + COL_Q + h * 64 + 8 * hi;
-        f32x16 O[2][2];
-#pragma unroll
-        for (int db = 0; db < 2; ++db) { O[db][0] = f32x16{}; O[db][1] = f32x16{}; }
-        float mrun[2] = {-1e30f, -1e30f}, lrun[2] = {0.f, 0.f};
-        for (int j = jstart; j < 9; ++j) {
-            const bf16* kp; const bf16* vp; int pitch;
-            if (samp && j < 8) { const size_t o = ((size_t)(l * NBS + b) * 512 + 64 * j) * 1024 + h * 64; kp = C.KC + o; vp = C.VC + o; pitch = 1024; }
-            else { const size_t row = samp ? (size_t)rq0 : (size_t)(b * LP + 64 * (n - 8 + j)); kp = C.PROJ + row * NIN + COL_K + h * 64; vp = C.PROJ + row * NIN + COL_V + h * 64; pitch = NIN; }
-            asm volatile("s_waitcnt lgkmcnt(0)" ::: "memory");
+    const int qi = 32 * qh + r32, sw = (r32 >> 1) & 7;
+    auto issue = [&](int h, int j, auto STC) {
+        constexpr int st = decltype(STC)::value;
+        const bf16* src; int pitch;
+        if (samp && j < 8) { src = (qh ? C.VC : C.KC) + ((size_t)(l * NBS + b) * 512 + 64 * j) * 1024 + h * 64; pitch = 1024; }
+        else { const size_t row = samp ? (size_t)rq0 : (size_t)(b * LP + 64 * (n - 8 + j)); src = C.PROJ + row * NIN + (qh ? COL_V : COL_K) + h * 64; pitch = NIN; }
+        LAS unsigned char* dst = KV + st * AT_STG + qh * 8192;
+        if (qh == 0) {
+#pragma unroll
+            for (int pc = 0; pc < 8; ++pc) { const int row = 8 * pc + (lane >> 3), ch = (lane & 7) ^ ((row >> 1) & 7);
+                __builtin_amdgcn_global_load_lds((const unsigned*)(src + (size_t)row * pitch + ch * 8), (LAS unsigned*)(dst + pc * 1024), 16, 0, 0); }
+        } else {
 #pragma unroll
             for (int pc = 0; pc < 8; ++pc)
-                __builtin_amdgcn_global_load_lds((const unsigned*)(vp + (size_t)(16 * (pc & 3) + (lane >> 2)) * pitch + (pc >> 2) * 32 + (lane & 3) * 8), (LAS unsigned*)(WL + pc * 1024), 16, 0, 0);
-            f32x16 S[2][2];
-#pragma unroll
-            for (int kb = 0; kb < 2; ++kb) { S[kb][0] = f32x16{}; S[kb][1] = f32x16{}; }
-#pragma unroll
-            for (int k = 0; k < 4; ++k) { const bf16x8 q0 = ld8(qp + 16 * k), q1 = ld8(qp + (size_t)32 * NIN + 16 * k);
-#pragma unroll
-                for (int kb = 0; kb < 2; ++kb) { const bf16x8 kf = ld8(kp + (size_t)(32 * kb + r32) * pitch + 16 * k + 8 * hi);
-                    S[kb][0] = mfma32(kf, q0, S[kb][0]); S[kb][1] = mfma32(kf, q1, S[kb][1]); } }
-            bf16x8 pf[2][4];
-            const int L0 = 64 * (8 - j);
-#pragma unroll
-            for (int qb = 0; qb < 2; ++qb) {
-                __builtin_amdgcn_sched_barrier(0);
-                float mx = -1e30f;
-                if (j <= 3) {
-#pragma unroll
-                    for (int kb = 0; kb < 2; ++kb)
-#pragma unroll
-                        for (int r = 0; r < 16; ++r) { const float s = S[kb][qb][r] * c1 + bconst; S[kb][qb][r] = s; mx = fmaxf(mx, s); }
-                } else {
-                    const int ybase = 320 - L0 - (32 * qb + r32) + 4 * hi;
-#pragma unroll
-                    for (int kb = 0; kb < 2; ++kb)
-#pragma unroll
-                        for (int r = 0; r < 16; ++r) { const float s = S[kb][qb][r] * c1 + TAB[ybase + 32 * kb + 8 * (r >> 2) + (r & 3)]; S[kb][qb][r] = s; mx = fmaxf(mx, s); }
-                }
-                mx = xh_max(mx);
-                const float mnew = fmaxf(mrun[qb], mx), alpha = ex2(mrun[qb] - mnew); mrun[qb] = mnew;
-                float rs = 0.f;
-#pragma unroll
-                for (int kb = 0; kb < 2; ++kb)
-#pragma unroll
-                    for (int r = 0; r < 16; ++r) { const float p = ex2(S[kb][qb][r] - mnew); S[kb][qb][r] = p; rs += p; }
-                lrun[qb] = lrun[qb] * alpha + rs;
-#pragma unroll
-                for (int db = 0; db < 2; ++db)
-#pragma unroll
-                    for (int r = 0; r < 16; ++r) O[db][qb][r] *= alpha;
-#pragma unroll
-                for (int ks = 0; ks < 4; ++ks) { const int kb = ks >> 1, s8 = 8 * (ks & 1); v4u w;
-                    w.x = pk2(S[kb][qb][s8], S[kb][qb][s8 + 1]); w.y = pk2(S[kb][qb][s8 + 2], S[kb][qb][s8 + 3]); w.z = pk2(S[kb][qb][s8 + 4], S[kb][qb][s8 + 5]); w.w = pk2(S[kb][qb][s8 + 6], S[kb][qb][s8 + 7]);
-                    pf[qb][ks] = __builtin_bit_cast(bf16x8, w); }
-            }
-            __builtin_amdgcn_sched_barrier(0);
-            asm volatile("s_waitcnt vmcnt(0)" ::: "memory");
-            LAS const unsigned char* vb = WL + (4 * hi + ((lane & 15) >> 2)) * 64 + ((lane >> 4) & 1) * 32 + (lane & 3) * 8;
-#pragma unroll
-            for (int ks = 0; ks < 4; ++ks)
-#pragma unroll
-                for (int db = 0; db < 2; ++db) { const s16x4 lo = lds_tr(vb + db * 4096 + ks * 1024), up = lds_tr(vb + db * 4096 + ks * 1024 + 512);
-                    const bf16x8 vf = {lo[0], lo[1], lo[2], lo[3], up[0], up[1], up[2], up[3]};
-                    O[db][0] = mfma32(vf, pf[0][ks], O[db][0]); O[db][1] = mfma32(vf, pf[1][ks], O[db][1]); }
+                __builtin_amdgcn_global_load_lds((const unsigned*)(src + (size_t)(16 * (pc & 3) + (lane >> 2)) * pitch + (pc >> 2) * 32 + (lane & 3) * 8), (LAS unsigned*)(dst + pc * 1024), 16, 0, 0);
         }
-#pragma unroll
-        for (int qb = 0; qb < 2; ++qb) { const float inv = 1.f / xh_sum(lrun[qb]); float sq = 0.f;
+    };
+    float tv[3];
+    auto tab_load = [&](int h) { const float* rb = C.in[I_RELB] + (size_t)(l * 16 + h) * 513;
+#pragma unroll
+        for (int k = 0; k < 3; ++k) { const int y = 192 * qh + lane + 64 * k; tv[k] = rb[y < 64 ? 512 : 576 - y]; } };
+    auto tab_store = [&](int buf) {
+#pragma unroll
+        for (int k = 0; k < 3; ++k) TAB[buf * 1536 + 192 * qh + lane + 64 * k] = tv[k] * LOG2E; };
+    bf16x8 qf[4], qn[4];
+    auto q_load = [&](int h, bf16x8 (&q)[4]) { const bf16* qp = C.PROJ + (size_t)(rq0 + qi) * NIN + COL_Q + h * 64 + 8 * hi;
+#pragma unroll
+        for (int k = 0; k < 4; ++k) q[k] = ld8(qp + 16 * k); };
+    tab_load(hd); tab_store(0); q_load(hd, qf); issue(hd, jstart, std::integral_constant<int, 0>{});
+    f32x16 O[2]; float mrun = -1e30f, lrun = 0.f, ssq_acc = 0.f;
+    O[0] = f32x16{}; O[1] = f32x16{};
+    int hg = 0, j = jstart;
+    auto step = [&](int s, auto CURC) {
+        constexpr int cur = decltype(CURC)::value;
+        const int h = 4 * hg + hd;
+        __builtin_amdgcn_s_waitcnt(0); asm volatile("s_barrier" ::: "memory");
+        if (s + 1 < nsteps) { if (j < 8) issue(h, j + 1, std::integral_constant<int, (cur ^ 1)>{}); else issue(h + 4, jstart, std::integral_constant<int, (cur ^ 1)>{}); }
+        const bool lastt = (j == 8), more = lastt && hg < 3;
+        if (more) { tab_load(h + 4); q_load(h + 4, qn); }
+        LAS const unsigned char* Kst = KV + cur * AT_STG; LAS const unsigned char* Vst = Kst + 8192; LAS const float* T = TAB + (hg & 1) * 1536;
+        f32x16 S[2];
+#pragma unroll
+        for (int kb = 0; kb < 2; ++kb) { S[kb] = f32x16{};
+#pragma unroll
+            for (int k = 0; k < 4; ++k) { const bf16x8 kf = *(const LAS bf16x8*)(Kst + (32 * kb + r32) * 128 + (((2 * k + hi) ^ sw) << 4)); S[kb] = mfma32(kf, qf[k], S[kb]); } }
+        float mx = -1e30f;
+        if (j <= 3) { const float bconst = T[0];
+#pragma unroll
+            for (int kb = 0; kb < 2; ++kb)
+#pragma unroll
+                for (int r = 0; r < 16; ++r) { const float sv = S[kb][r] * c1 + bconst; S[kb][r] = sv; mx = fmaxf(mx, sv); }
+        } else { const int ybase = 320 - 64 * (8 - j) - qi + 4 * hi;
+#pragma unroll
+            for (int kb = 0; kb < 2; ++kb)
+#pragma unroll
+                for (int r = 0; r < 16; ++r) { const float sv = S[kb][r] * c1 + T[ybase + 32 * kb + 8 * (r >> 2) + (r & 3)]; S[kb][r] = sv; mx = fmaxf(mx, sv); }
+        }
+        mx = xh_max(mx);
+        const float mnew = fmaxf(mrun, mx), alpha = ex2(mrun - mnew); mrun = mnew;
+        float rs = 0.f;
+#pragma unroll
+        for (int kb = 0; kb < 2; ++kb)
+#pragma unroll
+            for (int r = 0; r < 16; ++r) { const float p = ex2(S[kb][r] - mnew); S[kb][r] = p; rs += p; }
+        lrun = lrun * alpha + rs;
+#pragma unroll
+        for (int db = 0; db < 2; ++db)
+#pragma unroll
+            for (int r = 0; r < 16; ++r) O[db][r] *= alpha;
+        bf16x8 pf[4];
+#pragma unroll
+        for (int ks = 0; ks < 4; ++ks) { const int kb = ks >> 1, s8 = 8 * (ks & 1); v4u w;
+            w.x = pk2(S[kb][s8], S[kb][s8 + 1]); w.y = pk2(S[kb][s8 + 2], S[kb][s8 + 3]); w.z = pk2(S[kb][s8 + 4], S[kb][s8 + 5]); w.w = pk2(S[kb][s8 + 6], S[kb][s8 + 7]);
+            pf[ks] = __builtin_bit_cast(bf16x8, w); }
+        LAS const unsigned char* vb = Vst + (4 * hi + ((lane & 15) >> 2)) * 64 + ((lane >> 4) & 1) * 32 + (lane & 3) * 8;
+        const unsigned vba = (unsigned)(uintptr_t)vb;
+#pragma unroll
+        for (int kh = 0; kh < 2; ++kh) { s16x4 lo[2][2], up[2][2];
+#pragma unroll
+            for (int k2 = 0; k2 < 2; ++k2)
+#pragma unroll
+                for (int db = 0; db < 2; ++db) { const int ks = 2 * kh + k2;
+                    asm volatile("ds_read_b64_tr_b16 %0, %1 offset:%2" : "=v"(lo[k2][db]) : "v"(vba), "i"(db * 4096 + ks * 1024));
+                    asm volatile("ds_read_b64_tr_b16 %0, %1 offset:%2" : "=v"(up[k2][db]) : "v"(vba), "i"(db * 4096 + ks * 1024 + 512)); }
+            asm volatile("s_waitcnt lgkmcnt(0)" : "+v"(lo[0][0]), "+v"(lo[0][1]), "+v"(lo[1][0]), "+v"(lo[1][1]), "+v"(up[0][0]), "+v"(up[0][1]), "+v"(up[1][0]), "+v"(up[1][1]));
+#pragma unroll
+            for (int k2 = 0; k2 < 2; ++k2)
+#pragma unroll
+                for (int db = 0; db < 2; ++db) { const bf16x8 vf = {lo[k2][db][0], lo[k2][db][1], lo[k2][db][2], lo[k2][db][3], up[k2][db][0], up[k2][db][1], up[k2][db][2], up[k2][db][3]};
+                    O[db] = mfma32(vf, pf[2 * kh + k2], O[db]); } }
+        if (lastt) {
+            const float inv = 1.f / xh_sum(lrun); float sq = 0.f;
+            bf16* yp = C.HY + (size_t)(rq0 + qi) * DM + h * 64 + 4 * hi;
 #pragma unroll
             for (int db = 0; db < 2; ++db)
 #pragma unroll
                 for (int rr = 0; rr < 4; ++rr) { float o[4];
 #pragma unroll
-                    for (int e = 0; e < 4; ++e) { o[e] = O[db][qb][4 * rr + e] * inv; sq += o[e] * o[e]; }
-                    v2u w; w.x = pk2(o[0], o[1]); w.y = pk2(o[2], o[3]);
-                    *(LAS v2u*)(WL + (32 * qb + r32) * 144 + (32 * db + 8 * rr + 4 * hi) * 2) = w; }
-            ssq_acc[qb] += xh_sum(sq); }
-#pragma unroll
-        for (int it = 0; it < 8; ++it) { const int row = 8 * it + (lane >> 3), ch = lane & 7; const v4u v = *(const LAS v4u*)(WL + row * 144 + ch * 16);
-            *(v4u*)(C.HY + (size_t)(rq0 + row) * DM + h * 64 + ch * 8) = v; }
-    }
-    if (hi == 0) { ssq[wave * 64 + r32] = ssq_acc[0]; ssq[wave * 64 + 32 + r32] = ssq_acc[1]; }
+                    for (int e = 0; e < 4; ++e) { o[e] = O[db][4 * rr + e] * inv; sq += o[e] * o[e]; }
+                    v2u w; w.x = pk2(o[0], o[1]); w.y = pk2(o[2], o[3]); *(v2u*)(yp + 32 * db + 8 * rr) = w; }
+            ssq_acc += xh_sum(sq);
+            O[0] = f32x16{}; O[1] = f32x16{}; mrun = -1e30f; lrun = 0.f;
+            if (more) { tab_store((hg + 1) & 1);
+#pragma unroll
+                for (int k = 0; k < 4; ++k) qf[k] = qn[k]; }
+            ++hg; j = jstart;
+        } else ++j;
+    };
+    for (int s = 0; s < nsteps; s += 2) { step(s, std::integral_constant<int, 0>{}); step(s + 1, std::integral_constant<int, 1>{}); }
+    if (hi == 0) ssq[wave * 32 + r32] = ssq_acc;
     asm volatile("s_waitcnt vmcnt(0)" ::: "memory");
     __syncthreads();
-    if (C.tid < 64) { float t = 0.f;
-#pragma unroll
-        for (int w = 0; w < 8; ++w) t += ssq[w * 64 + C.tid];
+    if (C.tid < 64) { const int q2 = C.tid >> 5, rr = C.tid & 31; float t = 0.f;
+#pragma unroll
+        for (int w = 0; w < 4; ++w) t += ssq[(2 * w + q2) * 32 + rr];
         rstd_l[C.tid] = rsqrtf(t * (1.f / 1024.f) + EPSN); }
     __syncthreads();
     const float* gb = C.in[I_BNG] + (size_t)l * DM;
@@ -808,7 +866,7 @@
 #ifndef PHM
 #define PHM 0xff
 #endif
-    if ((PHM & 1) && IN(ph)) p0_prologue(C);
+    if ((PHM & 1) && IN(ph)) { p0_prologue(C, true); if (REP & 16) p0_prologue(C, false); }
     SEAM(ph); ++ph;
     if ((PHM & 2) && IN(ph)) norm_phase(C, 0);
     SEAM(ph); ++ph;
@@ -817,24 +875,32 @@
             pg8::Gemm g{C.HY, C.WIN + (size_t)l * NIN * DM, MT, NIN, DM}; pg8::StaticOrder S; S.init(MT, NIN, C.G, C.bid);
             pg8::EpiProj E{C.PROJ, C.out + O_KP + (size_t)l * NBP * 512 * 1024, C.out + O_VP + (size_t)l * NBP * 512 * 1024, C.out + O_KS + (size_t)l * NBS * 64 * 1024, C.out + O_VS + (size_t)l * NBS * 64 * 1024};
             pg8::gemm_phase<pg8::EpiProj, pg8::StaticOrder, true, true>(C.lds, g, S, E);
+            if (REP & 4) { __syncthreads(); pg8::gemm_phase<pg8::EpiProj, pg8::StaticOrder, true, true>(C.lds, g, S, E); }
         }
         SEAM(ph); ++ph;
-        if ((PHM & 8) && IN(ph)) { for (int u = C.bid; u < 512; u += C.G) ssm_local_unit(C, l, u); }
+        if ((PHM & 8) && IN(ph)) { for (int u = C.bid; u < 512; u += C.G) ssm_local_unit(C, l, u);
+            if (REP & 2) for (int u = C.bid; u < 512; u += C.G) ssm_local_unit(C, l, u); }
+        SEAM(ph); ++ph;
+        if ((PHM & 8) && IN(ph)) ssm_carry_phase(C, l);
         SEAM(ph); ++ph;
         if ((PHM & 0x70) && IN(ph)) {
             unsigned* ctr = C.ctl + CW_Q + 64 * 3 * l;
             if (PHM & 0x10) for (;;) { const int u = q_next(C, ctr); if (u >= 544) break; attn_unit(C, l, u); }
             if (PHM & 0x20) for (;;) { const int u = q_next(C, ctr + 64); if (u >= 544) break; ssm_main_unit(C, l, u); }
             if (PHM & 0x40) for (;;) { const int u = q_next(C, ctr + 128); if (u >= 544) break; pool_unit(C, l, u); }
+            if (REP & 1) for (;;) { const int u = q_next(C, ctr + 64 * 12); if (u >= 544) break; attn_unit(C, l, u); }
+            if (REP & 2) { for (;;) { const int u = q_next(C, ctr + 64 * 13); if (u >= 544) break; ssm_main_unit(C, l, u); }
+                           for (;;) { const int u = q_next(C, ctr + 64 * 14); if (u >= 544) break; pool_unit(C, l, u); } }
         }
         SEAM(ph); ++ph;
         if ((PHM & 0x80) && IN(ph)) {
             pg8::Gemm g{C.HY, C.WOUT + (size_t)l * DM * DM, MT, DM, DM}; pg8::StaticOrder S; S.init(MT, DM, C.G, C.bid);
             pg8::EpiRes E{l == 0 ? C.in[I_XP] : C.out, l == 0 ? C.in[I_XS] : C.out + (size_t)MP * DM, C.out, C.MOD + (size_t)l * 40 * NIN + 2 * DM};
             pg8::gemm_phase<pg8::EpiRes, pg8::StaticOrder, true, true>(C.lds, g, S, E);
+            if ((REP & 32) && l == 0) { __syncthreads(); pg8::gemm_phase<pg8::EpiRes, pg8::StaticOrder, true, true>(C.lds, g, S, E); }
         }
         SEAM(ph); ++ph;
-        if ((PHM & 2) && IN(ph)) norm_phase(C, l + 1);
+        if ((PHM & 2) && IN(ph)) { norm_phase(C, l + 1); if ((REP & 8) && l + 1 < DEPTH) norm_phase(C, l + 1); }
         SEAM(ph); ++ph;
     }
 #undef IN
```

New measurement: 7.310 ms. 12.0% less time.
